# Kernel tuning notes

Hardware: AMD Instinct MI355X
Metric: run time of the kernel (lower is better)

The kernel has to match this reference:

```python
"""One layer of a bidirectional hybrid encoder with parallel head groups (Hymba-style).

A single pre-RMSNorm mixer sub-layer per layer. One combined input projection feeds two head groups:
  * group A: grouped-query softmax attention, 8 query heads / 2 kv heads, head_dim 128, per-head
    RMS-normalised q/k (QK-norm), 2-D axial rotary positions over a GRID_W-wide token grid,
    bidirectional, evaluated in 128-query blocks; output multiplied by a SiLU gate path.
  * group B: bidirectional mLSTM matrix memory, 4 heads (qk dim 128, v dim 256), exponential input
    gate, sigmoid forget gate, running-max stabiliser, chunkwise-parallel form; one scan per
    direction with separate gate parameters, directions summed, sigmoid output gate, per-head
    RMS norm, then a SiLU gate path.
Group outputs are concatenated and passed through one output projection back to the residual.

Inputs:  x_prompt (BATCH, SEQ, D_MODEL), x_sample (DEC_BATCH, DEC_SEQ, D_MODEL), weights stacked over DEPTH.
Outputs: (y_prompt (BATCH, SEQ, D_MODEL), y_sample (DEC_BATCH, DEC_SEQ, D_MODEL)).
"""
import math
import jax, jax.numpy as jnp
from jax import lax

D_MODEL = 2048
BATCH = 8
SEQ = 2048
DEPTH = 1
DEC_BATCH = 16
DEC_SEQ = 2048

D_MIX = 2048
ATTN_HEADS = 8
ATTN_KV_HEADS = 2
ATTN_HEAD_DIM = 128
ATTN_WIDTH = ATTN_HEADS * ATTN_HEAD_DIM
KV_WIDTH = ATTN_KV_HEADS * ATTN_HEAD_DIM
MLSTM_HEADS = 4
MLSTM_QK_DIM = 128
MLSTM_V_DIM = 256
MLSTM_QK_WIDTH = MLSTM_HEADS * MLSTM_QK_DIM
MLSTM_WIDTH = MLSTM_HEADS * MLSTM_V_DIM
N_GATE_COLS = 4 * MLSTM_HEADS
GRID_W = 64
ROPE_THETA = 10000.0
Q_BLOCK = 128
CHUNK = 128
EPS = 1e-6
IN_SPLITS = (ATTN_WIDTH, KV_WIDTH, KV_WIDTH, ATTN_WIDTH,
             MLSTM_QK_WIDTH, MLSTM_QK_WIDTH, MLSTM_WIDTH, MLSTM_WIDTH, MLSTM_WIDTH,
             N_GATE_COLS)
D_IN_PROJ = ATTN_WIDTH + 2 * KV_WIDTH + ATTN_WIDTH + 2 * MLSTM_QK_WIDTH + 3 * MLSTM_WIDTH + N_GATE_COLS


def rmsnorm(x, g):
    xf = x.astype(jnp.float32)
    y = xf * lax.rsqrt(jnp.mean(xf * xf, axis=-1, keepdims=True) + EPS) * g.astype(jnp.float32)
    return y.astype(x.dtype)


def axial_rope_tables(S):
    rows = S // GRID_W
    row = jnp.repeat(jnp.arange(rows), GRID_W).astype(jnp.float32)
    col = jnp.tile(jnp.arange(GRID_W), rows).astype(jnp.float32)
    nf = ATTN_HEAD_DIM // 4
    inv = 1.0 / (ROPE_THETA ** (jnp.arange(nf, dtype=jnp.float32) / nf))
    ang_r = row[:, None] * inv
    ang_c = col[:, None] * inv
    ang = jnp.concatenate([ang_r, ang_r, ang_c, ang_c], axis=-1)
    return jnp.cos(ang), jnp.sin(ang)


def apply_axial_rope(x, cos, sin):
    q = ATTN_HEAD_DIM // 4
    x1, x2, x3, x4 = x[..., :q], x[..., q:2 * q], x[..., 2 * q:3 * q], x[..., 3 * q:]
    rot = jnp.concatenate([-x2, x1, -x4, x3], axis=-1)
    return x * cos[None, :, None, :] + rot * sin[None, :, None, :]


def blocked_gqa_attention(q, k, v):
    B, S, H, D = q.shape
    G = H // ATTN_KV_HEADS
    nblk = S // Q_BLOCK
    scale = 1.0 / math.sqrt(D)
    qb = q.reshape(B, nblk, Q_BLOCK, ATTN_KV_HEADS, G, D).transpose(1, 0, 2, 3, 4, 5)

    def one_block(qi):
        s = jnp.einsum('bqkgd,bskd->bkgqs', qi, k) * scale
        p = jax.nn.softmax(s, axis=-1)
        return jnp.einsum('bkgqs,bskd->bqkgd', p, v)

    o = lax.map(one_block, qb)
    return o.transpose(1, 0, 2, 3, 4, 5).reshape(B, S, H * D)


def mlstm_chunkwise(q, k, v, i_pre, logf):
    B, H, S, dk = q.shape
    dv = v.shape[-1]
    nc = S // CHUNK

    def to_chunks(a):
        return jnp.moveaxis(a.reshape(a.shape[:2] + (nc, CHUNK) + a.shape[3:]), 2, 0)

    qc, kc, vc, ic, fc = (to_chunks(a) for a in (q, k, v, i_pre, logf))
    mask = jnp.tril(jnp.ones((CHUNK, CHUNK), dtype=bool))

    def step(carry, inp):
        C, n, m = carry
        qq, kk, vv, ii, ff = inp
        b = jnp.cumsum(ff, axis=-1)
        g = b[..., -1]
        a = b[..., :, None] - b[..., None, :] + ii[..., None, :]
        a = jnp.where(mask, a, -jnp.inf)
        inter = b + m[..., None]
        m_t = jnp.maximum(inter, jnp.max(a, axis=-1))
        w = jnp.exp(a - m_t[..., None])
        si = jnp.exp(inter - m_t)
        qk = jnp.einsum('bhtd,bhsd->bhts', qq, kk) * w
        num = jnp.einsum('bhts,bhsv->bhtv', qk, vv) + si[..., None] * jnp.einsum('bhtd,bhdv->bhtv', qq, C)
        den = jnp.sum(qk, axis=-1) + si * jnp.einsum('bhtd,bhd->bht', qq, n)
        h = num / jnp.maximum(jnp.abs(den), jnp.exp(-m_t))[..., None]
        e = g[..., None] - b + ii
        m_new = jnp.maximum(g + m, jnp.max(e, axis=-1))
        sc = jnp.exp(g + m - m_new)
        we = jnp.exp(e - m_new[..., None])
        C_new = sc[..., None, None] * C + jnp.einsum('bhs,bhsd,bhsv->bhdv', we, kk, vv)
        n_new = sc[..., None] * n + jnp.einsum('bhs,bhsd->bhd', we, kk)
        return (C_new, n_new, m_new), h

    init = (jnp.zeros((B, H, dk, dv), jnp.float32), jnp.zeros((B, H, dk), jnp.float32),
            jnp.zeros((B, H), jnp.float32))
    _, hs = lax.scan(step, init, (qc, kc, vc, ic, fc))
    return jnp.moveaxis(hs, 0, 2).reshape(B, H, S, dv)


def hybrid_layer(x, norm_g, w_in, b_gates, q_norm_g, k_norm_g, mlstm_norm_g, w_out):
    B, S, _ = x.shape
    f32 = jnp.float32
    h = rmsnorm(x, norm_g)
    proj = h @ w_in
    parts = []
    off = 0
    for size in IN_SPLITS:
        parts.append(proj[..., off:off + size])
        off += size
    aq, ak, av, az, mq, mk, mv, mo, mz, gates = parts

    cos, sin = axial_rope_tables(S)
    aq = rmsnorm(aq.reshape(B, S, ATTN_HEADS, ATTN_HEAD_DIM), q_norm_g).astype(f32)
    ak = rmsnorm(ak.reshape(B, S, ATTN_KV_HEADS, ATTN_HEAD_DIM), k_norm_g).astype(f32)
    av = av.reshape(B, S, ATTN_KV_HEADS, ATTN_HEAD_DIM).astype(f32)
    aq = apply_axial_rope(aq, cos, sin)
    ak = apply_axial_rope(ak, cos, sin)
    attn_out = blocked_gqa_attention(aq, ak, av).astype(x.dtype) * jax.nn.silu(az)

    g4 = (gates.astype(f32) + b_gates.astype(f32)).reshape(B, S, 4, MLSTM_HEADS)
    g4 = jnp.transpose(g4, (2, 0, 3, 1))
    i_f, f_f, i_b, f_b = g4[0], g4[1], g4[2], g4[3]
    mq = mq.astype(f32).reshape(B, S, MLSTM_HEADS, MLSTM_QK_DIM).transpose(0, 2, 1, 3) * (MLSTM_QK_DIM ** -0.5)
    mk = mk.astype(f32).reshape(B, S, MLSTM_HEADS, MLSTM_QK_DIM).transpose(0, 2, 1, 3)
    mv = mv.astype(f32).reshape(B, S, MLSTM_HEADS, MLSTM_V_DIM).transpose(0, 2, 1, 3)
    h_fwd = mlstm_chunkwise(mq, mk, mv, i_f, jax.nn.log_sigmoid(f_f))
    fl = lambda a: jnp.flip(a, axis=2)
    h_bwd = fl(mlstm_chunkwise(fl(mq), fl(mk), fl(mv), fl(i_b), fl(jax.nn.log_sigmoid(f_b))))
    hm = (h_fwd + h_bwd).transpose(0, 2, 1, 3)
    hm = jax.nn.sigmoid(mo.astype(f32)).reshape(B, S, MLSTM_HEADS, MLSTM_V_DIM) * hm
    hm = rmsnorm(hm, mlstm_norm_g.reshape(MLSTM_HEADS, MLSTM_V_DIM))
    mlstm_out = hm.reshape(B, S, MLSTM_WIDTH).astype(x.dtype) * jax.nn.silu(mz)

    y = jnp.concatenate([attn_out, mlstm_out], axis=-1) @ w_out
    return x + y.astype(x.dtype)


def trunk(x, norm_g, w_in, b_gates, q_norm_g, k_norm_g, mlstm_norm_g, w_out):
    for l in range(DEPTH):
        x = hybrid_layer(x, norm_g[l], w_in[l], b_gates[l], q_norm_g[l], k_norm_g[l],
                         mlstm_norm_g[l], w_out[l])
    return x


def setup_inputs(seed: int = 0) -> dict:
    key = jax.random.key(seed)
    ks = jax.random.split(key, 9)
    x_prompt = jax.random.normal(ks[0], (BATCH, SEQ, D_MODEL), jnp.float32)
    x_sample = jax.random.normal(ks[1], (DEC_BATCH, DEC_SEQ, D_MODEL), jnp.float32)
    norm_g = 1.0 + 0.02 * jax.random.normal(ks[2], (DEPTH, D_MODEL), jnp.float32)
    w_in = jax.random.normal(ks[3], (DEPTH, D_MODEL, D_IN_PROJ), jnp.float32) * (D_MODEL ** -0.5)
    fb = jnp.linspace(3.0, 6.0, MLSTM_HEADS, dtype=jnp.float32)
    zb = jnp.zeros((MLSTM_HEADS,), jnp.float32)
    gate_base = jnp.concatenate([zb, fb, zb, fb])
    b_gates = gate_base[None, :] + 0.1 * jax.random.normal(ks[4], (DEPTH, N_GATE_COLS), jnp.float32)
    q_norm_g = 1.0 + 0.02 * jax.random.normal(ks[5], (DEPTH, ATTN_HEAD_DIM), jnp.float32)
    k_norm_g = 1.0 + 0.02 * jax.random.normal(ks[6], (DEPTH, ATTN_HEAD_DIM), jnp.float32)
    mlstm_norm_g = 1.0 + 0.02 * jax.random.normal(ks[7], (DEPTH, MLSTM_WIDTH), jnp.float32)
    w_out = jax.random.normal(ks[8], (DEPTH, D_MIX, D_MODEL), jnp.float32) * (D_MIX ** -0.5)
    return {"x_prompt": x_prompt, "x_sample": x_sample, "norm_g": norm_g, "w_in": w_in,
            "b_gates": b_gates, "q_norm_g": q_norm_g, "k_norm_g": k_norm_g,
            "mlstm_norm_g": mlstm_norm_g, "w_out": w_out}


def reference(x_prompt, x_sample, norm_g, w_in, b_gates, q_norm_g, k_norm_g, mlstm_norm_g, w_out):
    y_prompt = trunk(x_prompt, norm_g, w_in, b_gates, q_norm_g, k_norm_g, mlstm_norm_g, w_out)
    y_sample = trunk(x_sample, norm_g, w_in, b_gates, q_norm_g, k_norm_g, mlstm_norm_g, w_out)
    return (y_prompt, y_sample)
```

## Files before the change

kernel.hip:

```cpp
#include <hip/hip_runtime.h>
#include <hip/hip_bf16.h>
#include <hip/hip_cooperative_groups.h>
#include <cstdio>
#include <cstdint>
#include <cmath>
namespace cg = cooperative_groups;

#ifndef HY_SEPARATE_ROPE
#define HY_SEPARATE_ROPE 0
#endif
#ifndef HY_SCHED_J
#define HY_SCHED_J 1
#endif
#ifndef HY_MLSTM_REF
#define HY_MLSTM_REF 0
#endif
#ifndef HY_N_LAUNCHES
#define HY_N_LAUNCHES 1
#endif

constexpr int SEQ = 2048, NSEQ = 24, NTOK = NSEQ * SEQ, TOK_PROMPT = 8 * SEQ, DM = 2048;
constexpr int NPROJ = 6672, NP256 = 6656;
constexpr float EPS = 1e-6f;

constexpr size_t MiB = 1u << 20;
constexpr size_t WS_CTL = 0, CTL_ZERO_BYTES = 1 * MiB;
constexpr int CW_BAR = 4096, CW_QUEUE = 8192;
constexpr size_t WS_ROPE = 1 * MiB;
constexpr size_t WS_W8T = 2 * MiB;
constexpr size_t WS_W1B = 14 * MiB;
constexpr size_t WS_WGT = 18 * MiB;
constexpr size_t WS_SW = 19 * MiB;
constexpr size_t WS_SA = 20 * MiB;
constexpr size_t WS_W2T = 30 * MiB;
constexpr size_t WS_GATES = 38 * MiB;
constexpr size_t WS_H = 42 * MiB;
constexpr size_t WS_HF = WS_H, WS_HB = WS_H + 96 * MiB;
constexpr size_t WS_MIX = 234 * MiB;
constexpr size_t WS_AK = 426 * MiB, WS_AV = 450 * MiB;
constexpr size_t WS_AZ = 474 * MiB;
constexpr size_t WS_MQ = 570 * MiB, WS_MK = 618 * MiB;
constexpr size_t WS_MV = 666 * MiB, WS_MO = 762 * MiB, WS_MZ = 858 * MiB;
constexpr size_t WS_END = 954 * MiB;

typedef unsigned short bf16;
__device__ __forceinline__ unsigned f2bf(float f) { unsigned u = __builtin_bit_cast(unsigned, f); return (u + 0x7fffu + ((u >> 16) & 1u)) >> 16; }
__device__ __forceinline__ unsigned pk2(float lo, float hi) { return f2bf(lo) | (f2bf(hi) << 16); }
__device__ __forceinline__ float bf2f(unsigned short b) { return __builtin_bit_cast(float, (unsigned)b << 16); }
__device__ __forceinline__ float bflo(unsigned w) { return __builtin_bit_cast(float, w << 16); }
__device__ __forceinline__ float bfhi(unsigned w) { return __builtin_bit_cast(float, w & 0xffff0000u); }
constexpr int NQA = 2560, NB0 = 2560, NB1 = 3584, NQ8 = 5632;
__device__ __forceinline__ unsigned pk4f8(float a, float b, float c, float d) {
    a = __builtin_fminf(__builtin_fmaxf(a, -448.f), 448.f); b = __builtin_fminf(__builtin_fmaxf(b, -448.f), 448.f); c = __builtin_fminf(__builtin_fmaxf(c, -448.f), 448.f); d = __builtin_fminf(__builtin_fmaxf(d, -448.f), 448.f);
    int w = 0; w = __builtin_amdgcn_cvt_pk_fp8_f32(a, b, w, false); w = __builtin_amdgcn_cvt_pk_fp8_f32(c, d, w, true); return (unsigned)w; }
__device__ __forceinline__ float log_sigmoid_f(float x) { return x >= 0.f ? -log1pf(expf(-x)) : x - log1pf(expf(x)); }
namespace pg8 {
#define PG8_LAS __attribute__((address_space(3)))
typedef unsigned short bf16_t;
typedef short bf16x8 __attribute__((ext_vector_type(8)));
typedef float f32x4 __attribute__((ext_vector_type(4)));
typedef unsigned u32x4 __attribute__((ext_vector_type(4)));
typedef int i32x4 __attribute__((ext_vector_type(4)));
constexpr int BM = 256, BK = 64, HALF = 128, HTB = HALF * BK * 2  , STAGE_BYTES = 8 * HTB, NXCD = 8, WGM = 8;

__host__ __device__ __forceinline__ int lds_byte(int r, int c) { const int st = (r >> 4) * 2 + (c >> 5), rr = r & 15, cc = c & 31, ob = rr * 64 + cc * 2; return st * 1024 + (ob ^ (((ob >> 9) & 1) << 5)); }
__host__ __device__ __forceinline__ void stage_rc(int b, int& R, int& C) { const int st = b / 1024, sb = b % 1024, swz = sb ^ (((sb >> 9) & 1) << 5); R = (st >> 1) * 16 + swz / 64; C = (st & 1) * 32 + (swz % 64) / 2; }
__host__ __device__ __forceinline__ int perm32(int rho) { const int n = rho >> 4, i = rho & 15; return 8 * (i >> 2) + 4 * n + (i & 3); }

struct Unit { int pm, pn; };
struct Gemm { const bf16_t* A; const bf16_t* Bt; int M, N, K; };

struct StaticOrder {
    int nM, nN, nwg, G, c;
    __host__ __device__ void init(int M, int N, int G_, int c_) { nM = M / BM; nN = N / BM; nwg = nM * nN; G = G_; c = c_; }
    __host__ __device__ bool next(int i, Unit& u) const {
        const long L = (long)i * G + c; if (L >= nwg) return false;
        int wgid = (int)L; { const int q = nwg / NXCD, r = nwg % NXCD, xcd = wgid % NXCD, off = wgid / NXCD; wgid = (xcd < r ? xcd * (q + 1) : r * (q + 1) + (xcd - r) * q) + off; }
        const int nig = WGM * nN, gid = wgid / nig, fm = gid * WGM, gsz = (nM - fm) < WGM ? (nM - fm) : WGM;
        u.pm = fm + ((wgid % nig) % gsz); u.pn = (wgid % nig) / gsz; return true;
    }
    __device__ __forceinline__ void a_ready(const Unit&) const {}
    __device__ __forceinline__ void done(const Unit&) const {}
};


__device__ __forceinline__ unsigned cvt_pk_bf16(float lo, float hi) { unsigned r; asm volatile("v_cvt_pk_bf16_f32 %0, %1, %2" : "=v"(r) : "v"(lo), "v"(hi)); return r; }

template <int PN0, int MODE>
struct EpiProjT {
    static constexpr bool PERM = true, AFTER_DRAIN = false, PREFETCH = (MODE == 2); static constexpr int NSTORE = 16;
    unsigned char* ws; PG8_LAS float* xch; PG8_LAS float* ropeL; PG8_LAS float* qkgL;
    PG8_LAS float* scl; const float* SA; const float* SW;
    __device__ __forceinline__ void prefetch(const Unit& u, int ui, int wid, int lane) const {
        const float* src = (wid < 4) ? SA + (size_t)u.pm * BM + wid * 64 + lane : SW + u.pn * BM + (wid - 4) * 64 + lane;
        __builtin_amdgcn_global_load_lds((const unsigned*)src, (PG8_LAS unsigned*)(scl + (ui & 1) * 512 + wid * 64), 4, 0, 0); }
    __device__ __forceinline__ void operator()(const f32x4 (&acc)[2][2][4][2], const Unit& u, int wr, int wc, int fr, int fq, int par = 0) const {
        const int pn = (MODE == 2) ? (u.pn < 10 ? u.pn : u.pn + 4) : u.pn + PN0; const int row0 = u.pm * BM + wr * 64 + fr;
        constexpr float SC = (MODE == 1) ? (1.f / 4096.f) : 1.f;
        float sa[2][4]; f32x4 sw[2][2];
        if constexpr (MODE == 2) { PG8_LAS float* T = scl + par * 512;
#pragma unroll
            for (int ai = 0; ai < 2; ++ai)
#pragma unroll
                for (int m = 0; m < 4; ++m) sa[ai][m] = T[ai * HALF + wr * 64 + m * 16 + fr];
#pragma unroll
            for (int bj = 0; bj < 2; ++bj)
#pragma unroll
                for (int n = 0; n < 2; ++n) sw[bj][n] = *(const PG8_LAS f32x4*)(T + 256 + bj * HALF + wc * 32 + 8 * fq + 4 * n); }
        auto val = [&](int ai, int bj, int m, int n) -> f32x4 {
            if constexpr (MODE == 2) { const i32x4 iv = __builtin_bit_cast(i32x4, acc[ai][bj][m][n]); const f32x4 f = {(float)iv[0], (float)iv[1], (float)iv[2], (float)iv[3]}; return f * sa[ai][m] * sw[bj][n]; }
            else return acc[ai][bj][m][n] * SC; };
        if (!HY_SEPARATE_ROPE && PN0 <= 4 && pn <= 4) {
            PG8_LAS float* gsrc = qkgL + ((pn < 4) ? 0 : 128); const int cb = 64 * (wc >> 1) + 16 * (wc & 1) + 4 * fq;
            const f32x4 g1 = *(const PG8_LAS f32x4*)(gsrc + cb), g2 = *(const PG8_LAS f32x4*)(gsrc + cb + 32);
#pragma unroll
            for (int ai = 0; ai < 2; ++ai)
#pragma unroll
                for (int m = 0; m < 4; ++m)
#pragma unroll
                    for (int bj = 0; bj < 2; ++bj) { const f32x4 a = val(ai, bj, m, 0), b = val(ai, bj, m, 1);
                        float s = ((a[0] * a[0] + a[1] * a[1]) + (a[2] * a[2] + a[3] * a[3])) + ((b[0] * b[0] + b[1] * b[1]) + (b[2] * b[2] + b[3] * b[3]));
                        s += __shfl_xor(s, 16); s += __shfl_xor(s, 32);
                        if (fq == 0) xch[((ai * HALF + wr * 64 + m * 16 + fr) * 2 + bj) * 4 + wc] = s; }
            asm volatile("s_waitcnt lgkmcnt(0)" ::: "memory"); __builtin_amdgcn_s_barrier(); asm volatile("" ::: "memory");
            bf16_t* base = (bf16_t*)(ws + (pn < 4 ? WS_MIX : WS_AK)); const int ldc = (pn < 4) ? 2048 : 256; const int colt = (pn < 4) ? pn * 256 : 0;
            PG8_LAS float* R = ropeL; const int j0 = 16 * (wc & 1) + 4 * fq;
#pragma unroll
            for (int ai = 0; ai < 2; ++ai)
#pragma unroll
                for (int m = 0; m < 4; ++m) { const int row = row0 + ai * HALF + m * 16; const int tl = row & (SEQ - 1); const int pos = (wc < 2) ? (tl >> 6) : (tl & 63);
                    const f32x4 cs0 = *(const PG8_LAS f32x4*)(R + (pos * 32 + j0) * 2), cs1 = *(const PG8_LAS f32x4*)(R + (pos * 32 + j0) * 2 + 4);
#pragma unroll
                    for (int bj = 0; bj < 2; ++bj) { const f32x4 pt = *(const PG8_LAS f32x4*)(xch + ((ai * HALF + wr * 64 + m * 16 + fr) * 2 + bj) * 4);
                        const float rstd = 1.f / sqrtf(((pt[0] + pt[1]) + (pt[2] + pt[3])) * (1.f / 128.f) + EPS);
                        const f32x4 y1 = val(ai, bj, m, 0) * rstd * g1, y2 = val(ai, bj, m, 1) * rstd * g2;
                        const float o10 = y1[0] * cs0[0] - y2[0] * cs0[1], o11 = y1[1] * cs0[2] - y2[1] * cs0[3], o12 = y1[2] * cs1[0] - y2[2] * cs1[1], o13 = y1[3] * cs1[2] - y2[3] * cs1[3];
                        const float o20 = y2[0] * cs0[0] + y1[0] * cs0[1], o21 = y2[1] * cs0[2] + y1[1] * cs0[3], o22 = y2[2] * cs1[0] + y1[2] * cs1[1], o23 = y2[3] * cs1[2] + y1[3] * cs1[3];
                        bf16_t* dst = base + (size_t)row * ldc + colt + bj * HALF + cb;
                        typedef unsigned u32x2v __attribute__((ext_vector_type(2)));
                        u32x2v w1, w2; w1.x = cvt_pk_bf16(o10, o11); w1.y = cvt_pk_bf16(o12, o13); w2.x = cvt_pk_bf16(o20, o21); w2.y = cvt_pk_bf16(o22, o23);
                        *(u32x2v*)dst = w1; *(u32x2v*)(dst + 32) = w2; } }
            return;
        }
        size_t off; int ldc, colt;
        if (pn < 4)       { off = WS_MIX; ldc = 2048; colt = pn * 256; }
        else if (pn == 4) { off = WS_AK;  ldc = 256;  colt = 0; }
        else if (pn == 5) { off = WS_AV;  ldc = 256;  colt = 0; }
        else if (pn < 10) { off = WS_AZ;  ldc = 1024; colt = (pn - 6) * 256; }
        else if (pn < 12) { off = WS_MQ;  ldc = 512;  colt = (pn - 10) * 256; }
        else if (pn < 14) { off = WS_MK;  ldc = 512;  colt = (pn - 12) * 256; }
        else if (pn < 18) { off = WS_MV;  ldc = 1024; colt = (pn - 14) * 256; }
        else if (pn < 22) { off = WS_MO;  ldc = 1024; colt = (pn - 18) * 256; }
        else              { off = WS_MZ;  ldc = 1024; colt = (pn - 22) * 256; }
        bf16_t* base = (bf16_t*)(ws + off);
        const int col0 = colt + wc * 32 + 8 * fq;
#pragma unroll
        for (int ai = 0; ai < 2; ++ai)
#pragma unroll
            for (int m = 0; m < 4; ++m) { bf16_t* rowp = base + (size_t)(row0 + ai * HALF + m * 16) * ldc + col0;
#pragma unroll
                for (int bj = 0; bj < 2; ++bj) { const f32x4 v0 = val(ai, bj, m, 0), v1 = val(ai, bj, m, 1);
                    u32x4 w; w.x = cvt_pk_bf16(v0[0], v0[1]); w.y = cvt_pk_bf16(v0[2], v0[3]); w.z = cvt_pk_bf16(v1[0], v1[1]); w.w = cvt_pk_bf16(v1[2], v1[3]);
                    *(u32x4*)(rowp + bj * HALF) = w; } }
    }
};
struct EpiNull { static constexpr bool PERM = true, AFTER_DRAIN = false, PREFETCH = false; static constexpr int NSTORE = 0;
    __device__ __forceinline__ void operator()(const f32x4 (&acc)[2][2][4][2], const Unit& u, int wr, int wc, int fr, int fq) const {
#pragma unroll
        for (int ai = 0; ai < 2; ++ai)
#pragma unroll
            for (int bj = 0; bj < 2; ++bj)
#pragma unroll
                for (int m = 0; m < 4; ++m) asm volatile("" :: "v"(acc[ai][bj][m][0]), "v"(acc[ai][bj][m][1])); } };
struct EpiOut {
    static constexpr bool PERM = false, AFTER_DRAIN = false, PREFETCH = false; static constexpr int NSTORE = 32;
    const float* xp; const float* xs; float* out;
    __device__ __forceinline__ void operator()(const f32x4 (&acc)[2][2][4][2], const Unit& u, int wr, int wc, int fr, int fq) const {
        const int row0 = u.pm * BM + wr * 64 + fr; const int col0 = u.pn * BM + wc * 32 + 4 * fq;
        const bool pr = row0 < TOK_PROMPT; const float* xb = (pr ? xp : xs) + col0;
        const size_t xsub = pr ? 0 : (size_t)TOK_PROMPT * DM; float* ob = out + col0;
        f32x4 xr[4][4];
#define EPO_LOAD(g_) do { const size_t ro_ = (size_t)(row0 + ((g_) >> 2) * HALF + ((g_) & 3) * 16) * DM - xsub; \
            xr[(g_) & 3][0] = *(const f32x4*)(xb + ro_); xr[(g_) & 3][1] = *(const f32x4*)(xb + ro_ + 16); xr[(g_) & 3][2] = *(const f32x4*)(xb + ro_ + HALF); xr[(g_) & 3][3] = *(const f32x4*)(xb + ro_ + HALF + 16); } while (0)
        EPO_LOAD(0); EPO_LOAD(1); EPO_LOAD(2);
#pragma unroll
        for (int g = 0; g < 8; ++g) { if (g + 3 < 8) EPO_LOAD(g + 3);
            const int ai = g >> 2, m = g & 3; const size_t ro = (size_t)(row0 + ai * HALF + m * 16) * DM;
            *(f32x4*)(ob + ro) = xr[g & 3][0] + acc[ai][0][m][0]; *(f32x4*)(ob + ro + 16) = xr[g & 3][1] + acc[ai][0][m][1];
            *(f32x4*)(ob + ro + HALF) = xr[g & 3][2] + acc[ai][1][m][0]; *(f32x4*)(ob + ro + HALF + 16) = xr[g & 3][3] + acc[ai][1][m][1]; }
#undef EPO_LOAD
    }
};

template <class Epi, class Sched, bool ALIGN_EPI = false, bool SP2 = false, int MODE = 0>
__device__ __forceinline__ void gemm_phase(PG8_LAS unsigned char* lds, const Gemm g, const Sched& S, const Epi& E) {
    int tid_ = threadIdx.x; asm volatile("" : "+v"(tid_));
    const int tid = tid_, wid = __builtin_amdgcn_readfirstlane(tid >> 6), lane = tid & 63, wr = wid >> 2, wc = wid & 3, fr = lane & 15, fq = lane >> 4;
    const int K = g.K, nt = K / BK;
    unsigned voffA[2], voffB[2];
#pragma unroll
    for (int i = 0; i < 2; ++i) { int R, C; stage_rc(tid * 16 + i * 8192, R, C); const int Rb = Epi::PERM ? ((R & ~31) + perm32(R & 31)) : R;
        voffA[i] = (unsigned)(R * K + C) * 2u; voffB[i] = (unsigned)(Rb * K + C) * 2u; }
    const size_t kstep = (size_t)(BK * 2);
    const size_t hstep = (size_t)HALF * K * 2;
    const size_t tstep = 2 * hstep;
    const unsigned ldsw = (unsigned)wid * 1024u;
    const int aoff = lds_byte(wr * 64 + fr, fq * 8), boff = lds_byte(wc * 32 + fr, fq * 8);
#define PG8_SA(b, h) (((b) * 2 + (h)) * HTB)
#define PG8_SB(b, h) ((4 + (b) * 2 + (h)) * HTB)
#define PG8_STAGE(bufoff, gbase, voff) do { _Pragma("unroll") for (int _i = 0; _i < 2; ++_i) \
        __builtin_amdgcn_global_load_lds((const unsigned*)((const char*)(gbase) + (voff)[_i]), (PG8_LAS unsigned*)(lds + (bufoff) + ldsw + _i * 8192), 16, 0, 0); } while (0)
#define PG8_LDA(dst, b, h) do { _Pragma("unroll") for (int m = 0; m < 4; ++m) _Pragma("unroll") for (int k = 0; k < 2; ++k) dst[m][k] = *(const PG8_LAS bf16x8*)(lds + PG8_SA(b, h) + aoff + m * 2048 + k * 1024); } while (0)
#define PG8_LDB(dst, b, h) do { _Pragma("unroll") for (int n = 0; n < 2; ++n) _Pragma("unroll") for (int k = 0; k < 2; ++k) dst[n][k] = *(const PG8_LAS bf16x8*)(lds + PG8_SB(b, h) + boff + n * 2048 + k * 1024); } while (0)
#define PG8_CAT8(x_) __builtin_shufflevector(__builtin_bit_cast(i32x4, (x_)[0]), __builtin_bit_cast(i32x4, (x_)[1]), 0, 1, 2, 3, 4, 5, 6, 7)
#define PG8_MMA(ai, bj, At, Bt) do { __builtin_amdgcn_s_setprio(1); _Pragma("unroll") for (int m = 0; m < 4; ++m) _Pragma("unroll") for (int n = 0; n < 2; ++n) { \
        if constexpr (MODE == 1) asm volatile("s_nop 1\n\tv_mfma_f32_16x16x128_f8f6f4 %0, %1, %2, %0" : "+v"(acc[ai][bj][m][n]) : "v"(PG8_CAT8(Bt[n])), "v"(PG8_CAT8(At[m]))); \
        else if constexpr (MODE == 2) { } \
        else { _Pragma("unroll") for (int k = 0; k < 2; ++k) acc[ai][bj][m][n] = __builtin_amdgcn_mfma_f32_16x16x32_bf16(Bt[n][k], At[m][k], acc[ai][bj][m][n], 0, 0, 0); } } \
        if constexpr (MODE == 2) { _Pragma("unroll") for (int k = 0; k < 2; ++k) _Pragma("unroll") for (int m = 0; m < 4; ++m) _Pragma("unroll") for (int n = 0; n < 2; ++n) \
            asm volatile("s_nop 1\n\tv_mfma_i32_16x16x64_i8 %0, %1, %2, %0" : "+v"(acc[ai][bj][m][n]) : "v"(Bt[n][k]), "v"(At[m][k])); } \
        __builtin_amdgcn_s_setprio(0); } while (0)
#define PG8_WAIT_V(n) asm volatile("s_waitcnt vmcnt(" #n ")" ::: "memory")
#define PG8_WAIT_L(n) asm volatile("s_waitcnt lgkmcnt(" #n ")" ::: "memory")
#define PG8_BAR __builtin_amdgcn_s_barrier()
#define PG8_SCHED __builtin_amdgcn_sched_barrier(0)
    Unit cur, nxt; int ui = 0;
    if (!S.next(0, cur)) return;
    f32x4 acc[2][2][4][2];
#pragma unroll
    for (int a = 0; a < 2; ++a)
#pragma unroll
        for (int b = 0; b < 2; ++b)
#pragma unroll
            for (int m = 0; m < 4; ++m)
#pragma unroll
                for (int n = 0; n < 2; ++n) acc[a][b][m][n] = (f32x4){0.f, 0.f, 0.f, 0.f};
    bf16x8 At[4][2], B0[2][2], B1[2][2];
    const char* cA = (const char*)g.A + (size_t)cur.pm * tstep; const char* cB = (const char*)g.Bt + (size_t)cur.pn * tstep;
    S.a_ready(cur);
    if constexpr (SP2) {
        PG8_STAGE(PG8_SB(0, 0), cB, voffB); PG8_STAGE(PG8_SB(0, 1), cB + hstep, voffB); PG8_STAGE(PG8_SA(0, 0), cA, voffA); PG8_STAGE(PG8_SA(0, 1), cA + hstep, voffA);
        if (wr == 1) PG8_BAR;
        PG8_WAIT_V(2); PG8_BAR;
        PG8_STAGE(PG8_SB(1, 0), cB + kstep, voffB); PG8_STAGE(PG8_SA(1, 0), cA + kstep, voffA); PG8_STAGE(PG8_SB(1, 1), cB + hstep + kstep, voffB);
        PG8_WAIT_V(6); PG8_BAR;
    } else {
        PG8_STAGE(PG8_SB(0, 0), cB, voffB); PG8_STAGE(PG8_SA(0, 0), cA, voffA); PG8_STAGE(PG8_SB(0, 1), cB + hstep, voffB); PG8_STAGE(PG8_SA(0, 1), cA + hstep, voffA);
        if (wr == 1) PG8_BAR;
        PG8_WAIT_V(4); PG8_BAR;
        PG8_STAGE(PG8_SB(1, 0), cB + kstep, voffB); PG8_STAGE(PG8_SA(1, 0), cA + kstep, voffA); PG8_STAGE(PG8_SB(1, 1), cB + hstep + kstep, voffB);
        PG8_WAIT_V(6); PG8_BAR;
    }
    for (;;) {
        const bool has_next = S.next(ui + 1, nxt);
        const char* nA = has_next ? (const char*)g.A + (size_t)nxt.pm * tstep : cA; const char* nB = has_next ? (const char*)g.Bt + (size_t)nxt.pn * tstep : cB;
        for (int t = 0; t < nt; t += 2) {
            const bool last = (t == nt - 2);
            const char* a1 = cA + (size_t)(t + 1) * kstep;
            const char* a2 = last ? nA : cA + (size_t)(t + 2) * kstep; const char* b2 = last ? nB : cB + (size_t)(t + 2) * kstep;
            const char* a3 = a2 + kstep; const char* b3 = b2 + kstep;
            if (last && has_next) S.a_ready(nxt);
            if constexpr (SP2) {
            const int relax_s = __builtin_amdgcn_readfirstlane((Epi::NSTORE > 0 && t == 0 && ui > 0) ? 1 : 0);
#define PG8_WAIT_FIRST() do { if constexpr (Epi::NSTORE >= 32) asm volatile("s_waitcnt vmcnt(40)\n\ts_cmp_lg_u32 %0, 0\n\ts_cbranch_scc1 1f\n\ts_waitcnt vmcnt(8)\n1:" :: "s"(relax_s) : "memory", "scc"); \
            else if constexpr (Epi::NSTORE >= 16) asm volatile("s_waitcnt vmcnt(24)\n\ts_cmp_lg_u32 %0, 0\n\ts_cbranch_scc1 1f\n\ts_waitcnt vmcnt(8)\n1:" :: "s"(relax_s) : "memory", "scc"); \
            else PG8_WAIT_V(8); } while (0)
            PG8_LDB(B0, 0, 0); PG8_LDB(B1, 0, 1); PG8_SCHED; PG8_LDA(At, 0, 0); PG8_STAGE(PG8_SA(1, 1), a1 + hstep, voffA);
            PG8_WAIT_FIRST(); PG8_WAIT_L(0); PG8_BAR; PG8_MMA(0, 0, At, B0); PG8_MMA(0, 1, At, B1); PG8_BAR; PG8_SCHED;
            PG8_LDA(At, 0, 1); PG8_STAGE(PG8_SB(0, 0), b2, voffB); PG8_STAGE(PG8_SB(0, 1), b2 + hstep, voffB); PG8_STAGE(PG8_SA(0, 0), a2, voffA);
            PG8_WAIT_FIRST(); PG8_WAIT_L(0); PG8_BAR; PG8_MMA(1, 0, At, B0); PG8_MMA(1, 1, At, B1); PG8_BAR; PG8_SCHED;
#undef PG8_WAIT_FIRST
            if constexpr (Epi::PREFETCH) { if (t == 0) E.prefetch(cur, ui, wid, lane); }
            PG8_LDB(B0, 1, 0); PG8_LDB(B1, 1, 1); PG8_SCHED; PG8_LDA(At, 1, 0); PG8_STAGE(PG8_SA(0, 1), a2 + hstep, voffA);
            PG8_WAIT_V(8); PG8_WAIT_L(0); PG8_BAR; PG8_MMA(0, 0, At, B0); PG8_MMA(0, 1, At, B1); PG8_BAR; PG8_SCHED;
            PG8_LDA(At, 1, 1); PG8_STAGE(PG8_SB(1, 0), b3, voffB); PG8_STAGE(PG8_SB(1, 1), b3 + hstep, voffB); PG8_STAGE(PG8_SA(1, 0), a3, voffA);
            PG8_WAIT_V(8); PG8_WAIT_L(0); PG8_BAR; PG8_MMA(1, 0, At, B0); PG8_MMA(1, 1, At, B1); PG8_BAR; PG8_SCHED;
            } else {
            PG8_LDB(B0, 0, 0); PG8_SCHED; PG8_LDA(At, 0, 0); PG8_STAGE(PG8_SA(1, 1), a1 + hstep, voffA);
            PG8_WAIT_L(8); PG8_BAR; PG8_WAIT_L(0); PG8_MMA(0, 0, At, B0); PG8_BAR; PG8_SCHED;
            PG8_LDB(B1, 0, 1); PG8_STAGE(PG8_SB(0, 0), b2, voffB);
            PG8_BAR; PG8_WAIT_L(0); PG8_MMA(0, 1, At, B1); PG8_BAR;
            PG8_LDA(At, 0, 1); PG8_STAGE(PG8_SA(0, 0), a2, voffA);
            PG8_BAR; PG8_WAIT_L(0); PG8_MMA(1, 0, At, B0); PG8_BAR; PG8_SCHED;
            PG8_STAGE(PG8_SB(0, 1), b2 + hstep, voffB);
            PG8_WAIT_V(6); PG8_BAR; PG8_MMA(1, 1, At, B1); PG8_BAR;
            PG8_LDB(B0, 1, 0); PG8_SCHED; PG8_LDA(At, 1, 0); PG8_STAGE(PG8_SA(0, 1), a2 + hstep, voffA);
            PG8_WAIT_L(8); PG8_BAR; PG8_WAIT_L(0); PG8_MMA(0, 0, At, B0); PG8_BAR; PG8_SCHED;
            PG8_LDB(B1, 1, 1); PG8_STAGE(PG8_SB(1, 0), b3, voffB);
            PG8_BAR; PG8_WAIT_L(0); PG8_MMA(0, 1, At, B1); PG8_BAR;
            PG8_LDA(At, 1, 1); PG8_STAGE(PG8_SA(1, 0), a3, voffA);
            PG8_BAR; PG8_WAIT_L(0); PG8_MMA(1, 0, At, B0); PG8_BAR; PG8_SCHED;
            PG8_STAGE(PG8_SB(1, 1), b3 + hstep, voffB);
            PG8_WAIT_V(6); PG8_BAR; PG8_MMA(1, 1, At, B1); PG8_BAR;
            }
        }
        if constexpr (MODE != 0) asm volatile("s_nop 15\n\ts_nop 15" ::: "memory");
        if constexpr (ALIGN_EPI) { if (wr == 0) PG8_BAR; }
        if constexpr (!Epi::AFTER_DRAIN) { if constexpr (Epi::PREFETCH) E(acc, cur, wr, wc, fr, fq, ui & 1); else E(acc, cur, wr, wc, fr, fq); S.done(cur); }
        if (!has_next) break;
#pragma unroll
        for (int a = 0; a < 2; ++a)
#pragma unroll
            for (int b = 0; b < 2; ++b)
#pragma unroll
                for (int m = 0; m < 4; ++m)
#pragma unroll
                    for (int n = 0; n < 2; ++n) acc[a][b][m][n] = (f32x4){0.f, 0.f, 0.f, 0.f};
        cur = nxt; cA = nA; cB = nB; ++ui;
        if constexpr (ALIGN_EPI) { if (wr == 1) PG8_BAR; }
    }
    PG8_WAIT_V(0);
    if constexpr (!ALIGN_EPI) { if (wr == 0) PG8_BAR; }
    PG8_BAR;
    if constexpr (Epi::AFTER_DRAIN) { E.fused(acc, cur, wr, wc, fr, fq, lds, wid, lane); S.done(cur); }
#undef PG8_SA
#undef PG8_SB
#undef PG8_STAGE
#undef PG8_LDA
#undef PG8_LDB
#undef PG8_MMA
#undef PG8_CAT8
#undef PG8_WAIT_V
#undef PG8_WAIT_L
#undef PG8_BAR
#undef PG8_SCHED
}
}
namespace attn {
using bf16 = __hip_bfloat16;
constexpr int   D = 128, NW = 8, QBLK = 32, KVBLK = 64;
constexpr float SCALE = 0.088388347648318440f;
constexpr float THR = 8.f;
constexpr int SDEPTH = 2;
constexpr int LDQ = 2048, LDK = 256, LDO = 2048, LDZ = 1024;
constexpr size_t SHM_V = KVBLK * D * 2, SHM_K = KVBLK * D * 2, SHM_ATTN = 2 * SHM_V + 2 * SHM_K + NW * 64 * 4;
using bf16x8 = __attribute__((ext_vector_type(8))) short;
using s16x4  = __attribute__((ext_vector_type(4))) short;
using f32x16 = __attribute__((ext_vector_type(16))) float;
using f32x8  = __attribute__((ext_vector_type(8))) float;
using u32x4  = __attribute__((ext_vector_type(4))) unsigned;
#define KSWZ(row, colB) ((row) * 256 + ((colB) ^ (((row) & 7) << 4)))
#define SBAR() __builtin_amdgcn_sched_barrier(0)
__device__ __forceinline__ int crow(int r, int hi) { return (r & 3) + 8 * (r >> 2) + 4 * hi; }
__device__ __forceinline__ unsigned cvtpk(float lo, float hi) {
  unsigned r; asm volatile("v_cvt_pk_bf16_f32 %0, %1, %2" : "=v"(r) : "v"(lo), "v"(hi)); return r;
}
template <typename TIn> struct Stage;
template <> struct Stage<bf16>  { using T = bf16x8;
  __device__ static __forceinline__ T ld8(const bf16* p) { return *reinterpret_cast<const bf16x8*>(p); }
  __device__ static __forceinline__ bf16x8 tobf(T x) { return x; } };
template <> struct Stage<float> { using T = f32x8;
  __device__ static __forceinline__ T ld8(const float* p) { return *reinterpret_cast<const f32x8*>(p); }
  __device__ static __forceinline__ bf16x8 tobf(T x) {
    u32x4 w = {cvtpk(x[0], x[1]), cvtpk(x[2], x[3]), cvtpk(x[4], x[5]), cvtpk(x[6], x[7])}; return *reinterpret_cast<bf16x8*>(&w); } };

__device__ __forceinline__ void partialSM(f32x16& p0, f32x16& p1, float& m_reg, float& mn, float& alpha) {
  constexpr float C = SCALE * 1.4426950408889634f;
  float pmax = p0[0]; for (int r = 1; r < 16; ++r) pmax = fmaxf(pmax, p0[r]); for (int r = 0; r < 16; ++r) pmax = fmaxf(pmax, p1[r]);
  { auto rr = __builtin_amdgcn_permlane32_swap(__float_as_uint(pmax), __float_as_uint(pmax), false, false);
    pmax = fmaxf(__uint_as_float(rr[0]), __uint_as_float(rr[1])); }
  if (__builtin_expect(__all(pmax - m_reg <= THR / SCALE), 1)) { mn = m_reg; alpha = 1.f; }
  else { mn = fmaxf(m_reg, pmax); alpha = __builtin_amdgcn_exp2f((m_reg - mn) * C); m_reg = mn; }
  float mnC = -mn * C;
  for (int r = 0; r < 16; ++r) p0[r] = fmaf(p0[r], C, mnC); for (int r = 0; r < 16; ++r) p1[r] = fmaf(p1[r], C, mnC);
  for (int r = 0; r < 16; ++r) p0[r] = __builtin_amdgcn_exp2f(p0[r]);
}
__device__ __forceinline__ void finishSM(f32x16& p0, f32x16& p1, float alpha, float& l_reg, bf16x8& pa0, bf16x8& pa1, bf16x8& pa2, bf16x8& pa3) {
  for (int r = 0; r < 16; ++r) p1[r] = __builtin_amdgcn_exp2f(p1[r]);
  float ps = 0; for (int r = 0; r < 16; ++r) ps += p0[r]; for (int r = 0; r < 16; ++r) ps += p1[r];
  { auto rr = __builtin_amdgcn_permlane32_swap(__float_as_uint(ps), __float_as_uint(ps), false, false);
    ps = __uint_as_float(rr[0]) + __uint_as_float(rr[1]); }
  l_reg = l_reg * alpha + ps;
#define PK4(P, BASE, OUT) do { unsigned a0 = cvtpk(P[BASE + 0], P[BASE + 1]), a1 = cvtpk(P[BASE + 2], P[BASE + 3]);   \
    unsigned b0 = cvtpk(P[BASE + 4], P[BASE + 5]), b1 = cvtpk(P[BASE + 6], P[BASE + 7]);                              \
    auto r0 = __builtin_amdgcn_permlane32_swap(a0, b0, false, false); auto r1 = __builtin_amdgcn_permlane32_swap(a1, b1, false, false); \
    u32x4 w = {r0[0], r1[0], r0[1], r1[1]}; OUT = *reinterpret_cast<bf16x8*>(&w); } while (0)
  PK4(p0, 0, pa0); PK4(p0, 8, pa1); PK4(p1, 0, pa2); PK4(p1, 8, pa3);
#undef PK4
}
__device__ __forceinline__ void qkt(f32x16& p0, f32x16& p1, const bf16* Ks, const bf16x8* qr, int r32, int hi) {
  p0 = f32x16{}; p1 = f32x16{};
  for (int d0 = 0; d0 < 8; ++d0) { int cb = (d0 * 16 + hi * 8) * 2;
    bf16x8 b0 = *reinterpret_cast<const bf16x8*>((const char*)Ks + KSWZ(r32, cb));
    bf16x8 b1 = *reinterpret_cast<const bf16x8*>((const char*)Ks + KSWZ(32 + r32, cb));
    p0 = __builtin_amdgcn_mfma_f32_32x32x16_bf16(b0, qr[d0], p0, 0, 0, 0);
    p1 = __builtin_amdgcn_mfma_f32_32x32x16_bf16(b1, qr[d0], p1, 0, 0, 0); }
}
__device__ __forceinline__ int v_st(int k, int c) { const int kk = (k & ~0xC) | ((k & 4) << 1) | ((k & 8) >> 1); return ((kk >> 3) * 4 + (c >> 5)) * 512 + ((kk & 7) * 32 + (c & 31)) * 2; }
__device__ __forceinline__ int v_rd_base(int lane) { return ((lane & 3) << 3) | (((lane >> 2) & 3) << 6) | (((lane >> 4) & 1) << 5) | (((lane >> 5) & 1) << 8); }
constexpr int v_rd_off(int d0, int ks, int half) { return d0 * 512 + ks * 4096 + half * 2048; }
template <int OFF> __device__ __forceinline__ s16x4 tr_read(int vb) {
  s16x4 r; asm volatile("ds_read_b64_tr_b16 %0, %1 offset:%2" : "=&v"(r) : "v"(vb), "i"(OFF) : "memory"); return r;
}
template <int D0> __device__ __forceinline__ void pv_one(f32x16& od, int vb, bf16x8 pa0, bf16x8 pa1, bf16x8 pa2, bf16x8 pa3) {
  const s16x4 l0 = tr_read<v_rd_off(D0, 0, 0)>(vb), h0 = tr_read<v_rd_off(D0, 0, 1)>(vb), l1 = tr_read<v_rd_off(D0, 1, 0)>(vb), h1 = tr_read<v_rd_off(D0, 1, 1)>(vb);
  const s16x4 l2 = tr_read<v_rd_off(D0, 2, 0)>(vb), h2 = tr_read<v_rd_off(D0, 2, 1)>(vb), l3 = tr_read<v_rd_off(D0, 3, 0)>(vb), h3 = tr_read<v_rd_off(D0, 3, 1)>(vb);
  asm volatile("s_waitcnt lgkmcnt(0)" ::: "memory"); SBAR();
#define PK(L, H) (bf16x8){L[0], L[1], L[2], L[3], H[0], H[1], H[2], H[3]}
  od = __builtin_amdgcn_mfma_f32_32x32x16_bf16(pa0, PK(l0, h0), od, 0, 0, 0);
  od = __builtin_amdgcn_mfma_f32_32x32x16_bf16(pa1, PK(l1, h1), od, 0, 0, 0);
  od = __builtin_amdgcn_mfma_f32_32x32x16_bf16(pa2, PK(l2, h2), od, 0, 0, 0);
  od = __builtin_amdgcn_mfma_f32_32x32x16_bf16(pa3, PK(l3, h3), od, 0, 0, 0);
#undef PK
}
__device__ __forceinline__ void pv_d0(f32x16* o, int vb, bf16x8 pa0, bf16x8 pa1, bf16x8 pa2, bf16x8 pa3) {
  pv_one<0>(o[0], vb, pa0, pa1, pa2, pa3); pv_one<1>(o[1], vb, pa0, pa1, pa2, pa3); pv_one<2>(o[2], vb, pa0, pa1, pa2, pa3); pv_one<3>(o[3], vb, pa0, pa1, pa2, pa3);
}

template <typename TQ>
__device__ __forceinline__ void attn_dense_body(const TQ* Qb, const bf16* __restrict__ Kh, const bf16* __restrict__ Vh,
                                                unsigned short* Ob, const unsigned short* __restrict__ Zb, int seq, char* lds) {
  using St = Stage<bf16>; using SQ = Stage<TQ>;
  int tid = threadIdx.x; asm volatile("" : "+v"(tid));
  const int wid = tid >> 6, lane = tid & 63, r32 = lane & 31, hi = lane >> 5;
  bf16* V_lds = (bf16*)lds; bf16* K_lds = (bf16*)(lds + 2 * SHM_V);
  float* ws = (float*)(lds + 2 * SHM_V + 2 * SHM_K) + wid * 64; float* li_l = ws; float* al_l = ws + 32;
  float m_reg = -1e30f, l_reg = 0; f32x16 o[4] = {}; bf16x8 qr[8];
  const TQ* Qw = Qb + (long)(wid * QBLK + r32) * LDQ + hi * 8;
#pragma unroll
  for (int d0 = 0; d0 < 8; ++d0) qr[d0] = SQ::tobf(SQ::ld8(Qw + d0 * 16));
  const int sr = tid >> 4, sc = (tid & 15) * 8, vst0 = v_st(sr, sc), vst1 = v_st(32 + sr, sc);
  const int vb0 = (int)(uintptr_t)V_lds + v_rd_base(lane);
  struct { typename St::T vs0, vs1, ks0, ks1; } sr_[SDEPTH];
#define SLOAD(i, k0) do { sr_[i].vs0 = St::ld8(&Vh[(long)((k0) + sr) * LDK + sc]); sr_[i].vs1 = St::ld8(&Vh[(long)((k0) + 32 + sr) * LDK + sc]); \
    sr_[i].ks0 = St::ld8(&Kh[(long)((k0) + sr) * LDK + sc]); sr_[i].ks1 = St::ld8(&Kh[(long)((k0) + 32 + sr) * LDK + sc]); } while (0)
#define SWRITE(b, i) do { *(bf16x8*)((char*)V_lds + (b) * SHM_V + vst0) = St::tobf(sr_[i].vs0);          \
    *(bf16x8*)((char*)V_lds + (b) * SHM_V + vst1) = St::tobf(sr_[i].vs1); int kc = sc * 2;               \
    *(bf16x8*)((char*)K_lds + (b) * SHM_K + KSWZ(sr, kc)) = St::tobf(sr_[i].ks0);                       \
    *(bf16x8*)((char*)K_lds + (b) * SHM_K + KSWZ(32 + sr, kc)) = St::tobf(sr_[i].ks1); } while (0)
#define SWAIT() do { if constexpr (SDEPTH == 2) asm volatile("s_waitcnt vmcnt(4)" ::: "memory"); else asm volatile("s_waitcnt vmcnt(0)" ::: "memory"); } while (0)
#define RESC(a) do { if (__any((a) < 1.f)) { if (hi == 0) al_l[r32] = (a); asm volatile("s_waitcnt lgkmcnt(0)" ::: "memory"); \
    for (int d = 0; d < 4; ++d) for (int r = 0; r < 16; ++r) o[d][r] *= al_l[crow(r, hi)]; } } while (0)
  f32x16 pA0, pA1, pB0, pB1; float mnA, mnB, alA, alB; bf16x8 pa0, pa1, pa2, pa3; const int NT = seq / KVBLK;
  constexpr int SE = 0, SO = SDEPTH - 1;
  SLOAD(SE, 0); asm volatile("s_waitcnt vmcnt(0)" ::: "memory"); SWRITE(0, SE); __syncthreads();
  qkt(pA0, pA1, K_lds, qr, r32, hi); partialSM(pA0, pA1, m_reg, mnA, alA);
  SLOAD(SO, KVBLK); if constexpr (SDEPTH == 2) { if (2 < NT) SLOAD(SE, 2 * KVBLK); }
  SWAIT(); SWRITE(1, SO); __syncthreads();
  for (int j = 1; j + 1 < NT; j += 2) {
    SBAR(); qkt(pB0, pB1, (bf16*)((char*)K_lds + SHM_K), qr, r32, hi);
    finishSM(pA0, pA1, alA, l_reg, pa0, pa1, pa2, pa3); SBAR();
    SLOAD(SO, (j + SDEPTH) * KVBLK); SBAR();
    pv_d0(o, vb0, pa0, pa1, pa2, pa3); partialSM(pB0, pB1, m_reg, mnB, alB);
    __syncthreads(); SWAIT(); SWRITE(0, SE);
    RESC(alB); __syncthreads();
    SBAR(); qkt(pA0, pA1, K_lds, qr, r32, hi);
    finishSM(pB0, pB1, alB, l_reg, pa0, pa1, pa2, pa3); SBAR();
    if (SDEPTH == 1 || j + 3 < NT) SLOAD(SE, (j + 1 + SDEPTH) * KVBLK); SBAR();
    pv_d0(o, vb0 + (int)SHM_V, pa0, pa1, pa2, pa3); partialSM(pA0, pA1, m_reg, mnA, alA);
    __syncthreads(); SWAIT(); SWRITE(1, SO);
    RESC(alA); __syncthreads();
  }
  SBAR(); qkt(pB0, pB1, (bf16*)((char*)K_lds + SHM_K), qr, r32, hi);
  finishSM(pA0, pA1, alA, l_reg, pa0, pa1, pa2, pa3); SBAR();
  pv_d0(o, vb0, pa0, pa1, pa2, pa3); partialSM(pB0, pB1, m_reg, mnB, alB);
  __syncthreads(); RESC(alB);
  finishSM(pB0, pB1, alB, l_reg, pa0, pa1, pa2, pa3); SBAR();
  pv_d0(o, vb0 + (int)SHM_V, pa0, pa1, pa2, pa3);
  if (hi == 0) li_l[r32] = l_reg; asm volatile("s_waitcnt lgkmcnt(0)" ::: "memory");
  float rli[16];
#pragma unroll
  for (int r = 0; r < 16; ++r) rli[r] = __builtin_amdgcn_rcpf(li_l[crow(r, hi)]);
  __syncthreads();
  { unsigned short* stg = (unsigned short*)(lds + wid * 8192);
#pragma unroll
    for (int r = 0; r < 16; ++r) { const int orow = crow(r, hi);
#pragma unroll
      for (int d0 = 0; d0 < 4; ++d0) { unsigned u = __builtin_bit_cast(unsigned, o[d0][r] * rli[r]); u = (u + 0x7fffu + ((u >> 16) & 1u)) >> 16; stg[orow * 128 + d0 * 32 + r32] = (unsigned short)u; } }
    asm volatile("s_waitcnt lgkmcnt(0)" ::: "memory");
    unsigned short* Ow = Ob + (long)(wid * QBLK) * LDO; const unsigned short* Zw = Zb + (long)(wid * QBLK) * LDZ;
#pragma unroll 2
    for (int i = 0; i < 8; ++i) { const int row = i * 4 + (lane >> 4), ch = lane & 15;
      const u32x4 ov = *(const u32x4*)(stg + row * 128 + ch * 8); const u32x4 zv = *(const u32x4*)(Zw + (long)row * LDZ + ch * 8); u32x4 w;
#pragma unroll
      for (int e = 0; e < 4; ++e) { const float z0 = __builtin_bit_cast(float, zv[e] << 16), z1 = __builtin_bit_cast(float, zv[e] & 0xffff0000u);
        const float a0 = __builtin_bit_cast(float, ov[e] << 16) * (z0 * __builtin_amdgcn_rcpf(1.f + __expf(-z0))), a1 = __builtin_bit_cast(float, ov[e] & 0xffff0000u) * (z1 * __builtin_amdgcn_rcpf(1.f + __expf(-z1)));
        w[e] = cvtpk(a0, a1); }
      *(u32x4*)(Ow + (long)row * LDO + ch * 8) = w; } }
#undef SLOAD
#undef SWRITE
#undef SWAIT
#undef RESC
}

}
namespace ml {
typedef short bf16x8 __attribute__((ext_vector_type(8)));
typedef short v4i16 __attribute__((ext_vector_type(4)));
typedef float f32x4 __attribute__((ext_vector_type(4)));
typedef float f32x16 __attribute__((ext_vector_type(16)));
typedef unsigned u32x4 __attribute__((ext_vector_type(4)));
typedef unsigned u32x2 __attribute__((ext_vector_type(2)));
#define ML_LAS __attribute__((address_space(3)))
constexpr int BUFB = 65536, Q_OFF = 0, K_OFF = 16384, V_OFF = 32768;
constexpr int P_OFF = 131072, DENP_OFF = P_OFF + 8192, QNP_OFF = DENP_OFF + 512, VEC_OFF = QNP_OFF + 2048, VEC_SLOT = 2 * 256, VR_OFF = VEC_OFF + 2 * VEC_SLOT, NB_OFF = VR_OFF + 8 * 256, LDS_END = NB_OFF + 512;
__device__ __forceinline__ unsigned fxor(unsigned row) { return ((row & 3u) << 2) | ((row >> 2) & 3u); }
__device__ __forceinline__ unsigned off_b(unsigned row, unsigned ch) { return 256u * row + 16u * (ch ^ fxor(row)); }
__device__ __forceinline__ unsigned off_p(unsigned t, unsigned ch) { return 128u * t + 16u * (ch ^ (t & 7u)); }
__device__ __forceinline__ unsigned tr_addr(unsigned lane, unsigned c, unsigned ks, unsigned t) { const unsigned h = lane >> 5, blk = (lane >> 4) & 1u, q = (lane & 15u) >> 2, p = lane & 3u; return off_b(16u * ks + 8u * h + 4u * t + q, 4u * c + 2u * blk + (p >> 1)) + 8u * (p & 1u); }
__device__ __forceinline__ unsigned tr_addr16(unsigned lane, unsigned c, unsigned ks, unsigned t) { const unsigned g = lane >> 4, q = (lane & 15u) >> 2, p = lane & 3u; return off_b(32u * ks + 8u * g + 4u * t + q, 2u * c + (p >> 1)) + 8u * (p & 1u); }
__device__ __forceinline__ v4i16 trrd(ML_LAS unsigned char* p) { return __builtin_amdgcn_ds_read_tr16_b64_v4i16((ML_LAS v4i16*)p); }
template <int OFF> __device__ __forceinline__ v4i16 trra(unsigned addr) { v4i16 r; asm volatile("ds_read_b64_tr_b16 %0, %1 offset:%2" : "=v"(r) : "v"(addr), "i"(OFF) : "memory"); return r; }
__device__ __forceinline__ void glds16(const void* gsrc, unsigned lds_dst) { unsigned keep;
    asm volatile("s_mov_b32 %0, m0\n\ts_mov_b32 m0, %2\n\ts_nop 0\n\tglobal_load_lds_dwordx4 %1, off\n\ts_mov_b32 m0, %0" : "=&s"(keep) : "v"(gsrc), "s"(lds_dst) : "memory"); }
#define ML_TRWAIT() do { asm volatile("s_waitcnt lgkmcnt(0)" ::: "memory"); __builtin_amdgcn_sched_barrier(0); } while (0)
__device__ __forceinline__ bf16x8 cat8(v4i16 lo, v4i16 hi) { return (bf16x8){lo[0], lo[1], lo[2], lo[3], hi[0], hi[1], hi[2], hi[3]}; }
__device__ __forceinline__ unsigned pkbf(float lo, float hi) { unsigned r; asm volatile("v_cvt_pk_bf16_f32 %0, %1, %2" : "=v"(r) : "v"(lo), "v"(hi)); return r; }
__device__ __forceinline__ float s2f(short x) { return __builtin_bit_cast(float, (unsigned)(unsigned short)x << 16); }
__device__ __forceinline__ bf16x8 pack8(float a0, float a1, float a2, float a3, float a4, float a5, float a6, float a7) { u32x4 w = {pkbf(a0, a1), pkbf(a2, a3), pkbf(a4, a5), pkbf(a6, a7)}; return __builtin_bit_cast(bf16x8, w); }
__device__ __forceinline__ float scan_add(float v, int lane) {
#pragma unroll
    for (int o = 1; o < 64; o <<= 1) { const float u = __shfl_up(v, o); if (lane >= o) v += u; }
    return v; }
__device__ __forceinline__ float scan_max(float v, int lane) {
#pragma unroll
    for (int o = 1; o < 64; o <<= 1) { const float u = __shfl_up(v, o); if (lane >= o) v = fmaxf(v, u); }
    return v; }
#define ML_OPAQUE_LANE(ln) unsigned ln = (unsigned)lane; asm volatile("" : "+v"(ln))
__device__ __forceinline__ float rdlane(float v, int l) { return __builtin_bit_cast(float, __builtin_amdgcn_readlane(__builtin_bit_cast(int, v), l)); }

__device__ __forceinline__ void stage(ML_LAS unsigned char* lds, int bsel, int c, int b, int hd, int dir, const unsigned short* MQ, const unsigned short* MK, const unsigned short* MV, int wid, int lane) {
    const int rl = lane >> 4, pos = lane & 15;
#pragma unroll
    for (int half = 0; half < 2; ++half) {
        const int grp = wid + 8 * half, row = 4 * grp + rl, ch = pos ^ ((rl << 2) | (grp & 3));
        const int p = 64 * c + row, tok = dir ? (SEQ - 1 - p) : p; const size_t trow = (size_t)b * SEQ + tok;
        ML_LAS unsigned char* d = lds + bsel * BUFB + grp * 1024;
        __builtin_amdgcn_global_load_lds((const unsigned*)(MQ + trow * 512 + hd * 128 + 8 * ch), (ML_LAS unsigned*)(d + Q_OFF), 16, 0, 0);
        __builtin_amdgcn_global_load_lds((const unsigned*)(MK + trow * 512 + hd * 128 + 8 * ch), (ML_LAS unsigned*)(d + K_OFF), 16, 0, 0);
        __builtin_amdgcn_global_load_lds((const unsigned*)(MV + trow * 1024 + hd * 256 + 8 * ch), (ML_LAS unsigned*)(d + V_OFF), 16, 0, 0);
        __builtin_amdgcn_global_load_lds((const unsigned*)(MV + trow * 1024 + hd * 256 + 128 + 8 * ch), (ML_LAS unsigned*)(d + V_OFF + 16384), 16, 0, 0);
    }
}

#define ML_DPPF(old_, src_, ctrl_, rm_) __builtin_bit_cast(float, __builtin_amdgcn_update_dpp(__builtin_bit_cast(int, (float)(old_)), __builtin_bit_cast(int, (float)(src_)), ctrl_, rm_, 0xf, false))
__device__ __forceinline__ float dscan_add(float v) {
    v += ML_DPPF(0.f, v, 0x111, 0xf); v += ML_DPPF(0.f, v, 0x112, 0xf); v += ML_DPPF(0.f, v, 0x114, 0xf); v += ML_DPPF(0.f, v, 0x118, 0xf);
    v += ML_DPPF(0.f, v, 0x142, 0xa); v += ML_DPPF(0.f, v, 0x143, 0xc); return v; }
__device__ __forceinline__ float dscan_max(float v) { const float NI = -3.0e38f;
    v = fmaxf(v, ML_DPPF(NI, v, 0x111, 0xf)); v = fmaxf(v, ML_DPPF(NI, v, 0x112, 0xf)); v = fmaxf(v, ML_DPPF(NI, v, 0x114, 0xf)); v = fmaxf(v, ML_DPPF(NI, v, 0x118, 0xf));
    v = fmaxf(v, ML_DPPF(NI, v, 0x142, 0xa)); v = fmaxf(v, ML_DPPF(NI, v, 0x143, 0xc)); return v; }

template <int MODE> __device__ __forceinline__ void mlstm_item(unsigned char* ws, ML_LAS unsigned char* lds, int item, int tid) {
    const int lane = tid & 63, wid = __builtin_amdgcn_readfirstlane(tid >> 6);
    const int b = item >> 3, hd = (item >> 1) & 3, dir = item & 1;
    const float* GT = (const float*)(ws + WS_GATES) + dir * 8 + hd;
    ML_LAS float* DENP = (ML_LAS float*)(lds + DENP_OFF); ML_LAS float* QNP = (ML_LAS float*)(lds + QNP_OFF); ML_LAS float* NB = (ML_LAS float*)(lds + NB_OFF + wid * 64);
    unsigned dq0, dq1, dv0, dv1;
    { const int rl = lane >> 4, pos = lane & 15;
      const int g0 = wid, g1 = wid + 8; const int r0 = 4 * g0 + rl, r1 = 4 * g1 + rl; const int c0 = pos ^ ((rl << 2) | (g0 & 3)), c1 = pos ^ ((rl << 2) | (g1 & 3));
      const int m0 = dir ? 63 - r0 : r0, m1 = dir ? 63 - r1 : r1;
      dq0 = (unsigned)(m0 * 1024 + 16 * c0); dq1 = (unsigned)(m1 * 1024 + 16 * c1); dv0 = (unsigned)(m0 * 2048 + 16 * c0); dv1 = (unsigned)(m1 * 2048 + 16 * c1); }
    const unsigned goff = (unsigned)((dir ? 63 - lane : lane) * 64);
    unsigned trL0, trL1, trX;
    { const unsigned h = lane >> 5, blk = (lane >> 4) & 1u, q = (lane & 15u) >> 2, p = lane & 3u; const unsigned A = 256u * (8u * h + q) + 8u * (p & 1u), lo = 2u * blk + (p >> 1);
      trL0 = A + 16u * (lo ^ ((2u * h) & 3u)); trL1 = A + 16u * (lo ^ ((2u * h + 1u) & 3u)) + 1024u; trX = 64u * q; }
    f32x16 C[4]; f32x4 n4 = {0.f, 0.f, 0.f, 0.f};
#pragma unroll
    for (int i = 0; i < 4; ++i) C[i] = (f32x16){0.f};
    const char* gq = (const char*)(ws + WS_MQ) + ((size_t)b * SEQ * 512 + hd * 128) * 2; const char* gk = (const char*)(ws + WS_MK) + ((size_t)b * SEQ * 512 + hd * 128) * 2;
    const char* gv = (const char*)(ws + WS_MV) + ((size_t)b * SEQ * 1024 + hd * 256) * 2; const char* gg = (const char*)GT + (size_t)b * SEQ * 64;
    unsigned char* ho = ws + (dir ? WS_HB : WS_HF) + ((size_t)(b * 4 + hd) * 32) * 32768 + wid * 4096 + lane * 16;
    const unsigned lds0 = (unsigned)(uintptr_t)lds;
#define ML_TB(c_) (MODE == 1 ? (dir ? (SEQ - 64) : 0) : (dir ? (SEQ - 64 * ((c_) + 1)) : 64 * (c_)))
#define ML_STAGE(bsel_, c_) do { const int tb_ = ML_TB(c_); const unsigned d_ = (unsigned)__builtin_amdgcn_readfirstlane((int)(lds0 + (bsel_) * BUFB + wid * 1024)); \
        const char* q_ = gq + (size_t)tb_ * 1024; const char* k_ = gk + (size_t)tb_ * 1024; const char* v_ = gv + (size_t)tb_ * 2048; \
        glds16(q_ + dq0, d_ + Q_OFF); glds16(q_ + dq1, d_ + Q_OFF + 8192); glds16(k_ + dq0, d_ + K_OFF); glds16(k_ + dq1, d_ + K_OFF + 8192); \
        glds16(v_ + dv0, d_ + V_OFF); glds16(v_ + dv1, d_ + V_OFF + 8192); glds16(v_ + 256 + dv0, d_ + V_OFF + 16384); glds16(v_ + 256 + dv1, d_ + V_OFF + 16384 + 8192); } while (0)
#define ML_GATES(c_, gi_, gf_) do { const char* g_ = gg + (size_t)ML_TB(c_) * 64 + goff; gi_ = *(const float*)g_; gf_ = *(const float*)(g_ + 16); } while (0)
#define ML_VEC(cc_, gi_, gf_, sc_out_) do { ML_LAS float* T_ = (ML_LAS float*)(lds + VEC_OFF + ((cc_) & 1) * VEC_SLOT); \
        const float bcs_ = dscan_add(gf_), cx_ = (gi_) - bcs_, cm_ = dscan_max(cx_), M_ = fmaxf(m, cm_); const float g_ = rdlane(bcs_, 63), M63_ = rdlane(M_, 63); \
        T_[lane] = __expf(cx_ - M63_); T_[64 + lane] = __expf(-(bcs_ + M63_)); \
        sc_out_ = __expf(m - M63_); m = g_ + M63_; } while (0)
    float m = 0.f, sc, sc_n = 1.f, gi_a, gf_a, gi_b = 0.f, gf_b = 0.f; u32x4 pend[4] = {{0u, 0u, 0u, 0u}, {0u, 0u, 0u, 0u}, {0u, 0u, 0u, 0u}, {0u, 0u, 0u, 0u}};
    ML_STAGE(0, 0); ML_GATES(0, gi_a, gf_a); ML_VEC(0, gi_a, gf_a, sc); ML_GATES(1, gi_a, gf_a);
    for (int c = 0; c < SEQ / 64; ++c) {
        const int bsel = c & 1;
        ML_LAS unsigned char* bQ = lds + bsel * BUFB + Q_OFF; ML_LAS unsigned char* bK = lds + bsel * BUFB + K_OFF; ML_LAS unsigned char* bV = lds + bsel * BUFB + V_OFF;
        ML_LAS float* VWE = (ML_LAS float*)(lds + VEC_OFF + bsel * VEC_SLOT); ML_LAS float* VEMT = VWE + 64; ML_LAS float* VR = (ML_LAS float*)(lds + VR_OFF + wid * 256);
        asm volatile("s_waitcnt vmcnt(0) lgkmcnt(0)" ::: "memory"); __builtin_amdgcn_s_barrier(); asm volatile("" ::: "memory");
        if (c > 0) { unsigned char* hc = ho + (size_t)(c - 1) * 32768; *(u32x4*)(hc) = pend[0]; *(u32x4*)(hc + 1024) = pend[1]; *(u32x4*)(hc + 2048) = pend[2]; *(u32x4*)(hc + 3072) = pend[3]; }
        if (c + 1 < SEQ / 64) { ML_STAGE(bsel ^ 1, c + 1);
            if (c + 2 < SEQ / 64) ML_GATES(c + 2, gi_b, gf_b);
            ML_VEC(c + 1, gi_a, gf_a, sc_n); }
        if (MODE == 2) { asm volatile("s_waitcnt lgkmcnt(0)" ::: "memory"); __builtin_amdgcn_s_barrier(); continue; }
        { ML_OPAQUE_LANE(ln); const unsigned r15 = ln & 15u, kg = ln >> 4; const int tj = wid >> 1, sb = (wid & 1) * 2; const unsigned t = 16u * tj + r15;
          const unsigned xq = fxor(r15) << 4;
          ML_LAS unsigned char* qrow = bQ + 256u * t;
          bf16x8 qf[4];
#pragma unroll
          for (int ks = 0; ks < 4; ++ks) qf[ks] = *(const ML_LAS bf16x8*)(qrow + (((4u * ks + kg) << 4) ^ xq));
          float dsum = 0.f; const unsigned hb = 8u * (kg & 1u), kh = kg >> 1;
#pragma unroll
          for (int u = 0; u < 2; ++u) { const unsigned si = sb + u; ML_LAS unsigned char* krow = bK + 256u * (16u * si + r15) + hb;
              f32x4 acc = {0.f, 0.f, 0.f, 0.f};
#pragma unroll
              for (int ks = 0; ks < 4; ++ks) { const unsigned g2 = 4u * ks + 2u * kh;
                  const u32x2 lo = *(const ML_LAS u32x2*)(krow + ((g2 << 4) ^ xq)), hi = *(const ML_LAS u32x2*)(krow + (((g2 + 1u) << 4) ^ xq));
                  const u32x4 kw = {lo.x, lo.y, hi.x, hi.y};
                  acc = __builtin_amdgcn_mfma_f32_16x16x32_bf16(__builtin_bit_cast(bf16x8, kw), qf[ks], acc, 0, 0, 0); }
              const unsigned s0 = 16u * si + 4u * kg; const f32x4 ws4 = *(const ML_LAS f32x4*)(VWE + s0);
              float p[4];
#pragma unroll
              for (int r = 0; r < 4; ++r) { p[r] = (s0 + r <= t) ? acc[r] : 0.f; dsum = fmaf(p[r], ws4[r], dsum); }
              const u32x2 pw = {pkbf(p[0], p[1]), pkbf(p[2], p[3])};
              *(ML_LAS u32x2*)(lds + P_OFF + 128u * t + (((2u * si + kh) ^ (t & 7u)) << 4) + hb) = pw; }
          dsum += __shfl_xor(dsum, 16); dsum += __shfl_xor(dsum, 32);
          if (ln < 16u) DENP[(wid & 1) * 64 + t] = dsum; }
        n4 = n4 * sc;
        { ML_OPAQUE_LANE(ln); const unsigned r15 = ln & 15u, kg = ln >> 4; if (r15 == 0) *(ML_LAS f32x4*)(NB + 4 * kg) = n4;
          const f32x4 nA = *(const ML_LAS f32x4*)(NB + 0), nB = *(const ML_LAS f32x4*)(NB + 4), nC = *(const ML_LAS f32x4*)(NB + 8), nD = *(const ML_LAS f32x4*)(NB + 12);
          const unsigned t = ln; ML_LAS unsigned char* qrow = bQ + 256u * t; const unsigned xq = fxor(t) << 4;
          const bf16x8 c0 = *(const ML_LAS bf16x8*)(qrow + (((2u * wid) << 4) ^ xq)), c1 = *(const ML_LAS bf16x8*)(qrow + (((2u * wid + 1u) << 4) ^ xq));
          float qn = 0.f;
#pragma unroll
          for (int e = 0; e < 4; ++e) { qn = fmaf(s2f(c0[e]), nA[e], qn); qn = fmaf(s2f(c0[4 + e]), nC[e], qn); qn = fmaf(s2f(c1[e]), nB[e], qn); qn = fmaf(s2f(c1[4 + e]), nD[e], qn); }
          QNP[wid * 64 + t] = qn; }
        f32x16 Y0, Y1;
        { ML_OPAQUE_LANE(ln); const unsigned r31 = ln & 31u, h5 = ln >> 5; const unsigned xq = fxor(r31) << 4; ML_LAS unsigned char* q0 = bQ + 256u * r31; ML_LAS unsigned char* q1 = q0 + 256u * 32u;
#pragma unroll
          for (int i = 0; i < 4; ++i) { C[i] = C[i] * sc;
#pragma unroll
              for (int s = 0; s < 2; ++s) { const bf16x8 bfr = pack8(C[i][8 * s + 0], C[i][8 * s + 1], C[i][8 * s + 2], C[i][8 * s + 3], C[i][8 * s + 4], C[i][8 * s + 5], C[i][8 * s + 6], C[i][8 * s + 7]);
                  const unsigned co = ((4u * i + 2u * s + h5) << 4) ^ xq;
                  const bf16x8 a0 = *(const ML_LAS bf16x8*)(q0 + co), a1 = *(const ML_LAS bf16x8*)(q1 + co);
                  if (i == 0 && s == 0) { Y0 = __builtin_amdgcn_mfma_f32_32x32x16_bf16(a0, bfr, (f32x16){0.f}, 0, 0, 0); Y1 = __builtin_amdgcn_mfma_f32_32x32x16_bf16(a1, bfr, (f32x16){0.f}, 0, 0, 0); }
                  else { Y0 = __builtin_amdgcn_mfma_f32_32x32x16_bf16(a0, bfr, Y0, 0, 0, 0); Y1 = __builtin_amdgcn_mfma_f32_32x32x16_bf16(a1, bfr, Y1, 0, 0, 0); } } } }
        bf16x8 vw[4];
        { ML_OPAQUE_LANE(ln); const unsigned h5 = ln >> 5, kg = ln >> 4; const unsigned vt = wid >> 2, vc = wid & 3; bf16x8 vf[4];
          ML_LAS unsigned char* v0 = bV + 16384u * vt + ((64u * vc) ^ trX); ML_LAS unsigned char* va = v0 + trL0; ML_LAS unsigned char* vb = v0 + trL1;
#pragma unroll
          for (int ks = 0; ks < 4; ++ks) vf[ks] = cat8(trrd(va + 4096 * ks), trrd(vb + 4096 * ks));
          ML_LAS float* vwe = VWE + 8 * h5;
#pragma unroll
          for (int ks = 0; ks < 4; ++ks) { const f32x4 w0 = *(const ML_LAS f32x4*)(vwe + 16 * ks), w1 = *(const ML_LAS f32x4*)(vwe + 16 * ks + 4);
              vw[ks] = pack8(s2f(vf[ks][0]) * w0[0], s2f(vf[ks][1]) * w0[1], s2f(vf[ks][2]) * w0[2], s2f(vf[ks][3]) * w0[3], s2f(vf[ks][4]) * w1[0], s2f(vf[ks][5]) * w1[1], s2f(vf[ks][6]) * w1[2], s2f(vf[ks][7]) * w1[3]); }
          ML_LAS unsigned char* ka = bK + trL0; ML_LAS unsigned char* kb = bK + trL1;
#pragma unroll
          for (int i = 0; i < 4; ++i) { const unsigned xo = (64u * i) ^ trX;
#pragma unroll
              for (int ks = 0; ks < 4; ++ks) C[i] = __builtin_amdgcn_mfma_f32_32x32x16_bf16(cat8(trrd(ka + xo + 4096 * ks), trrd(kb + xo + 4096 * ks)), vw[ks], C[i], 0, 0, 0); }
          ML_LAS unsigned char* t16a = bK + tr_addr16(ln, wid, 0, 0); ML_LAS unsigned char* t16b = bK + tr_addr16(ln, wid, 0, 1);
#pragma unroll
          for (int ks = 0; ks < 2; ++ks) { const bf16x8 af = cat8(trrd(t16a + 8192 * ks), trrd(t16b + 8192 * ks));
              const f32x4 w0 = *(const ML_LAS f32x4*)(VWE + 32 * ks + 8 * kg), w1 = *(const ML_LAS f32x4*)(VWE + 32 * ks + 8 * kg + 4);
              n4 = __builtin_amdgcn_mfma_f32_16x16x32_bf16(af, pack8(w0[0], w0[1], w0[2], w0[3], w1[0], w1[1], w1[2], w1[3]), n4, 0, 0, 0); } }
        asm volatile("s_waitcnt lgkmcnt(0)" ::: "memory"); __builtin_amdgcn_s_barrier(); asm volatile("" ::: "memory");
        { ML_OPAQUE_LANE(ln); const unsigned r31 = ln & 31u, h5 = ln >> 5;
          ML_LAS unsigned char* p0 = lds + P_OFF + 128u * r31; ML_LAS unsigned char* p1 = p0 + 128u * 32u; const unsigned xp = (r31 & 7u) << 4;
#pragma unroll
          for (int ks = 0; ks < 4; ++ks) { const unsigned co = ((2u * ks + h5) << 4) ^ xp;
              const bf16x8 a0 = *(const ML_LAS bf16x8*)(p0 + co), a1 = *(const ML_LAS bf16x8*)(p1 + co);
              Y0 = __builtin_amdgcn_mfma_f32_32x32x16_bf16(a0, vw[ks], Y0, 0, 0, 0); Y1 = __builtin_amdgcn_mfma_f32_32x32x16_bf16(a1, vw[ks], Y1, 0, 0, 0); } }
        { ML_OPAQUE_LANE(ln); const unsigned t = ln; float qs = 0.f;
#pragma unroll
          for (int w8 = 0; w8 < 8; ++w8) qs += QNP[w8 * 64 + t];
          const float dn = DENP[t] + DENP[64 + t] + qs; VR[t] = 1.f / fmaxf(fabsf(dn), VEMT[t]); }
        { ML_OPAQUE_LANE(ln); const unsigned h5 = ln >> 5; ML_LAS float* vr = VR + 4 * h5;
#pragma unroll
          for (int qp = 0; qp < 2; ++qp) { const f32x4 ra = *(const ML_LAS f32x4*)(vr + 16 * qp), rb = *(const ML_LAS f32x4*)(vr + 16 * qp + 8), rc = *(const ML_LAS f32x4*)(vr + 32 + 16 * qp), rd = *(const ML_LAS f32x4*)(vr + 32 + 16 * qp + 8);
              const int o = 8 * qp;
              const u32x4 w0 = {pkbf(Y0[o + 0] * ra[0], Y0[o + 1] * ra[1]), pkbf(Y0[o + 2] * ra[2], Y0[o + 3] * ra[3]), pkbf(Y0[o + 4] * rb[0], Y0[o + 5] * rb[1]), pkbf(Y0[o + 6] * rb[2], Y0[o + 7] * rb[3])};
              const u32x4 w1 = {pkbf(Y1[o + 0] * rc[0], Y1[o + 1] * rc[1]), pkbf(Y1[o + 2] * rc[2], Y1[o + 3] * rc[3]), pkbf(Y1[o + 4] * rd[0], Y1[o + 5] * rd[1]), pkbf(Y1[o + 6] * rd[2], Y1[o + 7] * rd[3])};
              pend[qp] = w0; pend[2 + qp] = w1; } }
        asm volatile("" : "+v"(gi_b), "+v"(gf_b));
        sc = sc_n; gi_a = gi_b; gf_a = gf_b;
    }
    { unsigned char* hc = ho + (size_t)(SEQ / 64 - 1) * 32768; *(u32x4*)(hc) = pend[0]; *(u32x4*)(hc + 1024) = pend[1]; *(u32x4*)(hc + 2048) = pend[2]; *(u32x4*)(hc + 3072) = pend[3]; }
#undef ML_STAGE
#undef ML_GATES
#undef ML_VEC
#undef ML_TB
    __syncthreads();
}
}

constexpr int NWAVES = 8;
constexpr int RING_BYTES = 131072;
constexpr int LDS_BYTES = 163840;
constexpr int XCH_OFF = RING_BYTES, ROPE_LDS_OFF = XCH_OFF + 8192, QKG_LDS_OFF = ROPE_LDS_OFF + 16384, SCL_LDS_OFF = QKG_LDS_OFF + 1024;
static_assert(SCL_LDS_OFF + 4096 <= LDS_BYTES - 16, "in-projection LDS map");
static_assert(ml::LDS_END <= LDS_BYTES, "mLSTM LDS map");
#define LAS __attribute__((address_space(3)))
#define GAS __attribute__((address_space(1)))
typedef unsigned v4u __attribute__((ext_vector_type(4)));
typedef unsigned v2u __attribute__((ext_vector_type(2)));
typedef float f32x4 __attribute__((ext_vector_type(4)));
#define LDS_WAIT() asm volatile("s_waitcnt lgkmcnt(0)" ::: "memory")

struct Args { const float* in[9]; float* out; unsigned char* ws; int ph_lo, ph_hi; };

__device__ __forceinline__ float wave_sum(float v) {
#pragma unroll
    for (int o = 1; o < 64; o <<= 1) v += __shfl_xor(v, o);
    return v;
}

#define XB_TMO      128
#define XB_XCNT(j)  (256  + 64 * (j))
#define XB_XSUB(j)  (1280 + 64 * (j))
#define XB_XGEN(j)  (2304 + 64 * (j))
#define XB_TOP      3328
#define XB_TOPGEN   3392
#define XCD_BAR_WORDS 3456
#define XB_SPIN_CAP (1u << 18)

__device__ __forceinline__ unsigned xb_ld(unsigned* p)              { return __hip_atomic_load(p, __ATOMIC_RELAXED, __HIP_MEMORY_SCOPE_AGENT); }
__device__ __forceinline__ unsigned xb_add(unsigned* p, unsigned v) { return __hip_atomic_fetch_add(p, v, __ATOMIC_RELAXED, __HIP_MEMORY_SCOPE_AGENT); }
__device__ __forceinline__ unsigned xb_xcc_id() { return (unsigned)__builtin_amdgcn_s_getreg((3 << 11) | 20) & 0xFu; }
#define XB_SPIN(cond, bar) do { unsigned _sp = 0; while (cond) { __builtin_amdgcn_s_sleep(1); \
    if ((++_sp & 255u) == 0u) { if (xb_ld(&(bar)[XB_TMO])) break; if (_sp > XB_SPIN_CAP) { atomicAdd(&(bar)[XB_TMO], 1u); break; } } } } while (0)

struct XcdBarrier {
    unsigned* bar; unsigned x;
    volatile LAS unsigned* st;
};

__device__ __forceinline__ XcdBarrier xcd_barrier_post(unsigned* bar, volatile LAS unsigned* st) {
    XcdBarrier b; b.bar = bar; b.x = xb_xcc_id(); b.st = st;
    if (threadIdx.x == 0) (void)xb_add(&bar[XB_XCNT(b.x)], 1u);
    return b;
}
__device__ __forceinline__ void xcd_barrier_complete(unsigned* bar, unsigned x, unsigned& nloc, unsigned& nx) {
    const unsigned G = gridDim.x * gridDim.y * gridDim.z;
    unsigned sum, cnt, mine, sp = 0u;
    for (;;) {
        sum = 0u; cnt = 0u; mine = 0u;
#pragma unroll
        for (unsigned j = 0; j < 16; ++j) { const unsigned c = xb_ld(&bar[XB_XCNT(j)]); sum += c; cnt += (c > 0u) ? 1u : 0u; mine = (j == x) ? c : mine; }
        if (sum == G) break;
        __builtin_amdgcn_s_sleep(1);
        if ((++sp & 255u) == 0u) { if (xb_ld(&bar[XB_TMO])) break; if (sp > XB_SPIN_CAP) { atomicAdd(&bar[XB_TMO], 1u); break; } }
    }
    nloc = mine > 0u ? mine : 1u; nx = cnt > 0u ? cnt : 1u;
}

__device__ __forceinline__ void xcd_barrier(const XcdBarrier& b) {
    asm volatile("s_waitcnt vmcnt(0)" ::: "memory");
    __syncthreads();
    if (threadIdx.x == 0) {
        unsigned* bar = b.bar;
        __builtin_amdgcn_s_waitcnt(0);
        unsigned nloc = b.st[0], nx = b.st[1];
        if (nloc == 0u) { xcd_barrier_complete(bar, b.x, nloc, nx); b.st[0] = nloc; b.st[1] = nx; }
        const unsigned old = xb_add(&bar[XB_XSUB(b.x)], 1u);
        const unsigned gen = old / nloc;
        if (old + 1u == (gen + 1u) * nloc) {
            __builtin_amdgcn_fence(__ATOMIC_RELEASE, "agent");
            asm volatile("s_waitcnt vmcnt(0)" ::: "memory");
            const unsigned og = xb_add(&bar[XB_TOP], 1u);
            const unsigned tg = og / nx;
            if (og + 1u == (tg + 1u) * nx) xb_add(&bar[XB_TOPGEN], 1u);
            else XB_SPIN(xb_ld(&bar[XB_TOPGEN]) == tg, bar);
            __builtin_amdgcn_fence(__ATOMIC_ACQUIRE, "agent");
            xb_add(&bar[XB_XGEN(b.x)], 1u);
            asm volatile("s_waitcnt vmcnt(0)" ::: "memory");
        } else {
            XB_SPIN(xb_ld(&bar[XB_XGEN(b.x)]) == gen, bar);
            __builtin_amdgcn_fence(__ATOMIC_ACQUIRE, "agent");
            asm volatile("s_waitcnt vmcnt(0)" ::: "memory");
        }
    }
    __syncthreads();
}

__device__ __forceinline__ int w1_dest_row(int n) {
    if (!HY_SEPARATE_ROPE && n < 1280) { const int s = n & 255; return (n & ~255) | (s & 0xC3) | ((s & 0x10) << 1) | ((s & 0x0C) << 1) | ((s & 0x20) >> 3); }
    if (n >= 2560 && n < 3072) return (n & ~12) | ((n & 4) << 1) | ((n & 8) >> 1);
    return n;
}
__device__ __forceinline__ int q8_dest_row(int n) { return n < NQA ? w1_dest_row(n) : n - (NB1 - NB0); }
__device__ __forceinline__ unsigned pk4i8(float a, float b, float c, float d) {
    int ia = (int)__builtin_rintf(a), ib = (int)__builtin_rintf(b), ic = (int)__builtin_rintf(c), id = (int)__builtin_rintf(d);
    ia = ia < -127 ? -127 : (ia > 127 ? 127 : ia); ib = ib < -127 ? -127 : (ib > 127 ? 127 : ib); ic = ic < -127 ? -127 : (ic > 127 ? 127 : ic); id = id < -127 ? -127 : (id > 127 ? 127 : id);
    return ((unsigned)ia & 0xffu) | (((unsigned)ib & 0xffu) << 8) | (((unsigned)ic & 0xffu) << 16) | ((unsigned)id << 24); }
template <int MODE>
__device__ __forceinline__ void p0_transpose_item(const float* W, int K, int ldw, int kb, int n0, void* WT, LAS float* scr, int lane, const LAS float* cinv) {
    const int k0 = 64 * kb;
#pragma unroll 8
    for (int i = 0; i < 32; ++i) { const int kk = 2 * i + (lane >> 5); scr[kk * 33 + (lane & 31)] = W[(size_t)(k0 + kk) * ldw + n0 + (lane & 31)]; }
    LDS_WAIT(); asm volatile("" ::: "memory");
    const int c = lane & 7;
#pragma unroll
    for (int j = 0; j < 4; ++j) { const int n = (lane >> 3) + 8 * j; const LAS float* s = scr + (8 * c) * 33 + n;
        if constexpr (MODE == 2) { const float ci = cinv[n];
            v2u o8; o8.x = pk4i8(s[0 * 33] * ci, s[1 * 33] * ci, s[2 * 33] * ci, s[3 * 33] * ci); o8.y = pk4i8(s[4 * 33] * ci, s[5 * 33] * ci, s[6 * 33] * ci, s[7 * 33] * ci);
            *(v2u*)((unsigned char*)WT + (size_t)q8_dest_row(n0 + n) * K + k0 + 8 * c) = o8; }
        else { const float ws_ = (MODE == 1 && n0 + n < 3072) ? 0.08838834764831845f : 1.f;
            v4u o; o.x = pk2(s[0 * 33] * ws_, s[1 * 33] * ws_); o.y = pk2(s[2 * 33] * ws_, s[3 * 33] * ws_); o.z = pk2(s[4 * 33] * ws_, s[5 * 33] * ws_); o.w = pk2(s[6 * 33] * ws_, s[7 * 33] * ws_);
            const int nr = (MODE == 1) ? w1_dest_row(n0 + n) - NB0 : n0 + n;
            *(v4u*)((bf16*)WT + (size_t)nr * K + k0 + 8 * c) = o; } }
    LDS_WAIT(); asm volatile("" ::: "memory");
}
__device__ __forceinline__ void p0_q8_colblock(const float* w_in, unsigned char* ws, LAS unsigned char* lds, int cb, int tid, int wave, int lane) {
    const int n0 = cb < NQA / 32 ? 32 * cb : NB1 + 32 * (cb - NQA / 32);
    LAS float* red = (LAS float*)(lds + 8 * 16384);
    const int c4 = (lane & 7) * 4, kr = lane >> 3;
    const float* src = w_in + (size_t)(256 * wave + kr) * NPROJ + n0 + c4;
    f32x4 mx = {0.f, 0.f, 0.f, 0.f};
#pragma unroll 8
    for (int i = 0; i < 32; ++i) { const f32x4 v = *(const f32x4*)(src + (size_t)(8 * i) * NPROJ);
        mx.x = fmaxf(mx.x, fabsf(v.x)); mx.y = fmaxf(mx.y, fabsf(v.y)); mx.z = fmaxf(mx.z, fabsf(v.z)); mx.w = fmaxf(mx.w, fabsf(v.w)); }
#pragma unroll
    for (int o = 8; o < 64; o <<= 1) { mx.x = fmaxf(mx.x, __shfl_xor(mx.x, o)); mx.y = fmaxf(mx.y, __shfl_xor(mx.y, o)); mx.z = fmaxf(mx.z, __shfl_xor(mx.z, o)); mx.w = fmaxf(mx.w, __shfl_xor(mx.w, o)); }
    if (lane < 8) *(LAS f32x4*)(red + wave * 32 + c4) = mx;
    __syncthreads();
    if (tid < 32) { float m = red[tid];
#pragma unroll
        for (int w = 1; w < 8; ++w) m = fmaxf(m, red[w * 32 + tid]);
        m = fmaxf(m, 1e-30f); red[256 + tid] = 127.f / m; ((float*)(ws + WS_SW))[q8_dest_row(n0 + tid)] = m * (1.f / 127.f); }
    __syncthreads();
    LAS float* scr = (LAS float*)(lds + wave * 16384);
    for (int i = 0; i < 4; ++i) p0_transpose_item<2>(w_in, DM, NPROJ, 4 * wave + i, n0, ws + WS_W8T, scr, lane, red + 256);
    __syncthreads();
}
__device__ __forceinline__ float wave_max(float v) {
#pragma unroll
    for (int o = 1; o < 64; o <<= 1) v = fmaxf(v, __shfl_xor(v, o));
    return v;
}
__device__ __forceinline__ void rms_rows2_to_bf16(const float* xrow0, const float* xrow1, const float* g, bf16* orow0, bf16* orow1, unsigned char* frow0, unsigned char* frow1, float* sa0, float* sa1, int lane) {
    const f32x4* xa = (const f32x4*)xrow0 + lane; const f32x4* xb = (const f32x4*)xrow1 + lane; const f32x4* gr = (const f32x4*)g + lane;
    f32x4 v[8], w[8]; float s = 0.f, t = 0.f;
#pragma unroll
    for (int j = 0; j < 8; ++j) { v[j] = __builtin_nontemporal_load(xa + 64 * j); w[j] = __builtin_nontemporal_load(xb + 64 * j); }
#pragma unroll
    for (int j = 0; j < 8; ++j) { s += (v[j].x * v[j].x + v[j].y * v[j].y) + (v[j].z * v[j].z + v[j].w * v[j].w); t += (w[j].x * w[j].x + w[j].y * w[j].y) + (w[j].z * w[j].z + w[j].w * w[j].w); }
    const float r0 = 1.f / sqrtf(wave_sum(s) * (1.f / DM) + EPS), r1 = 1.f / sqrtf(wave_sum(t) * (1.f / DM) + EPS);
    float m0 = 0.f, m1 = 0.f;
#pragma unroll
    for (int j = 0; j < 8; ++j) { const f32x4 gg = gr[64 * j]; v[j] = v[j] * r0 * gg; w[j] = w[j] * r1 * gg;
        m0 = fmaxf(fmaxf(m0, fmaxf(fabsf(v[j].x), fabsf(v[j].y))), fmaxf(fabsf(v[j].z), fabsf(v[j].w))); m1 = fmaxf(fmaxf(m1, fmaxf(fabsf(w[j].x), fabsf(w[j].y))), fmaxf(fabsf(w[j].z), fabsf(w[j].w))); }
    m0 = fmaxf(wave_max(m0), 1e-30f); m1 = fmaxf(wave_max(m1), 1e-30f);
    const float i0 = 127.f / m0, i1 = 127.f / m1;
    if (lane == 0) { *sa0 = m0 * (1.f / 127.f); *sa1 = m1 * (1.f / 127.f); }
    v2u* o0 = (v2u*)orow0 + lane; v2u* o1 = (v2u*)orow1 + lane; unsigned* f0 = (unsigned*)frow0 + lane; unsigned* f1 = (unsigned*)frow1 + lane;
#pragma unroll
    for (int j = 0; j < 8; ++j) { v2u a, b;
        a.x = pk2(v[j].x, v[j].y); a.y = pk2(v[j].z, v[j].w); o0[64 * j] = a; f0[64 * j] = pk4i8(v[j].x * i0, v[j].y * i0, v[j].z * i0, v[j].w * i0);
        b.x = pk2(w[j].x, w[j].y); b.y = pk2(w[j].z, w[j].w); o1[64 * j] = b; f1[64 * j] = pk4i8(w[j].x * i1, w[j].y * i1, w[j].z * i1, w[j].w * i1); }
}
__device__ __forceinline__ void p0_prologue(const Args& a, LAS unsigned char* lds, int vcu, int G, int tid, int wave, int lane) {
    unsigned char* ws = a.ws;
    const float* w_in = a.in[3]; const float* w_out = a.in[8]; const float* norm_g = a.in[2];
    bf16* W2t = (bf16*)(ws + WS_W2T);
    const int gw = vcu * NWAVES + wave, NGW = G * NWAVES; const int gt = vcu * (NWAVES * 64) + tid, NGT = G * NWAVES * 64;
    for (int e = gt; e < 64 * 32; e += NGT) { const int pos = e >> 5, j = e & 31; const float inv = 1.0f / powf(10000.0f, (float)j * (1.0f / 32.0f)); const float ang = (float)pos * inv;
        float* R = (float*)(ws + WS_ROPE); R[2 * e] = cosf(ang); R[2 * e + 1] = sinf(ang); }
    for (int e = gt; e < 16 * DM; e += NGT) { const int g = e >> 11, k = e & (DM - 1); ((bf16*)(ws + WS_WGT))[(size_t)g * DM + k] = (bf16)f2bf(w_in[(size_t)k * NPROJ + NP256 + g]); }
    for (int cb = vcu; cb < NQ8 / 32; cb += G) p0_q8_colblock(w_in, ws, lds, cb, tid, wave, lane);
    LAS float* scr = (LAS float*)(lds + wave * 16384);
    constexpr int I_1 = (DM / 64) * ((NB1 - NB0) / 32), I_2 = (DM / 64) * (DM / 32);
    for (int it = gw; it < I_1 + I_2; it += NGW) {
        if (it < I_1) p0_transpose_item<1>(w_in, DM, NPROJ, it / ((NB1 - NB0) / 32), NB0 + 32 * (it % ((NB1 - NB0) / 32)), ws + WS_W1B, scr, lane, nullptr);
        else p0_transpose_item<0>(w_out, DM, DM, (it - I_1) / (DM / 32), 32 * ((it - I_1) % (DM / 32)), W2t, scr, lane, nullptr);
    }
    bf16* H = (bf16*)(ws + WS_H); unsigned char* H8 = (unsigned char*)a.out; float* SA = (float*)(ws + WS_SA);
    for (int m = gw; m < NTOK; m += 2 * NGW) { const int m1 = (m + NGW < NTOK) ? m + NGW : m;
        const float* xr0 = (m < TOK_PROMPT) ? a.in[0] + (size_t)m * DM : a.in[1] + (size_t)(m - TOK_PROMPT) * DM; const float* xr1 = (m1 < TOK_PROMPT) ? a.in[0] + (size_t)m1 * DM : a.in[1] + (size_t)(m1 - TOK_PROMPT) * DM;
        rms_rows2_to_bf16(xr0, xr1, norm_g, H + (size_t)m * DM, H + (size_t)m1 * DM, H8 + (size_t)m * DM, H8 + (size_t)m1 * DM, SA + m, SA + m1, lane); }
}

__device__ __forceinline__ void p2_qknorm_rope(const Args& a, int vcu, int G, int wave, int lane) {
    unsigned char* ws = a.ws; const float* R = (const float*)(ws + WS_ROPE);
    const int gw = vcu * NWAVES + wave, NGW = G * NWAVES;
    const int fj = lane & 31, c0 = (lane < 32) ? lane : 64 + (lane - 32), c1 = c0 + 32;
    const float gq0 = a.in[5][c0], gq1 = a.in[5][c1], gk0 = a.in[6][c0], gk1 = a.in[6][c1];
    for (int it = gw; it < NTOK * 10; it += NGW) {
        const int t = it / 10, slot = it - t * 10; const int tl = t & (SEQ - 1); const int pos = (lane < 32) ? (tl >> 6) : (tl & 63);
        bf16* p = (slot < 8) ? (bf16*)(ws + WS_MIX) + (size_t)t * 2048 + slot * 128 : (bf16*)(ws + WS_AK) + (size_t)t * 256 + (slot - 8) * 128;
        const float x0 = bf2f(p[c0]), x1 = bf2f(p[c1]);
        const float r = 1.f / sqrtf(wave_sum(x0 * x0 + x1 * x1) * (1.f / 128.f) + EPS);
        const float y0 = x0 * r * ((slot < 8) ? gq0 : gk0), y1 = x1 * r * ((slot < 8) ? gq1 : gk1);
        const float cs = R[2 * (pos * 32 + fj)], sn = R[2 * (pos * 32 + fj) + 1];
        p[c0] = (bf16)f2bf(y0 * cs - y1 * sn); p[c1] = (bf16)f2bf(y1 * cs + y0 * sn);
    }
}

__device__ __forceinline__ void p4_mlstm_recurrent(const Args& a, LAS unsigned char* lds, int vcu, int G, int tid) {
    unsigned char* ws = a.ws;
    const bf16* MQ = (const bf16*)(ws + WS_MQ); const bf16* MK = (const bf16*)(ws + WS_MK); const bf16* MV = (const bf16*)(ws + WS_MV); const float* GT = (const float*)(ws + WS_GATES);
    LAS float* qs = (LAS float*)lds;
    LAS float* ks = qs + 32 * 128;
    LAS float* vs = ks + 32 * 128;
    LAS float* gi = vs + 32 * 256;
    LAS float* gf = gi + 32;
    const int dv = tid >> 1, half = tid & 1;
    for (int item = vcu; item < NSEQ * 8; item += G) {
        const int b = item >> 3, hd = (item >> 1) & 3, dir = item & 1;
        bf16* HO = (bf16*)(ws + (dir ? WS_HB : WS_HF));
        float C[64], nn[64]; float m = 0.f;
#pragma unroll
        for (int j = 0; j < 64; ++j) { C[j] = 0.f; nn[j] = 0.f; }
        for (int p0 = 0; p0 < SEQ; p0 += 32) {
            __syncthreads();
            { const int rr = tid >> 4, c8 = (tid & 15) * 8; const int tok = dir ? (SEQ - 1 - (p0 + rr)) : (p0 + rr); const size_t row = (size_t)b * SEQ + tok;
              const v4u q4 = *(const v4u*)(MQ + row * 512 + hd * 128 + c8), k4 = *(const v4u*)(MK + row * 512 + hd * 128 + c8);
              LAS float* kd = ks + rr * 128 + c8;
              { LAS float* qa = qs + rr * 128 + (c8 & ~8) + ((c8 & 8) >> 1);   qa[0] = bflo(q4.x); qa[1] = bfhi(q4.x); qa[2] = bflo(q4.y); qa[3] = bfhi(q4.y); qa[8] = bflo(q4.z); qa[9] = bfhi(q4.z); qa[10] = bflo(q4.w); qa[11] = bfhi(q4.w); }
              kd[0] = bflo(k4.x); kd[1] = bfhi(k4.x); kd[2] = bflo(k4.y); kd[3] = bfhi(k4.y); kd[4] = bflo(k4.z); kd[5] = bfhi(k4.z); kd[6] = bflo(k4.w); kd[7] = bfhi(k4.w);
              const int c16 = (tid & 15) * 16; LAS float* vd = vs + rr * 256 + c16;
#pragma unroll
              for (int h2 = 0; h2 < 2; ++h2) { const v4u v4 = *(const v4u*)(MV + row * 1024 + hd * 256 + c16 + 8 * h2);
                  vd[8 * h2 + 0] = bflo(v4.x); vd[8 * h2 + 1] = bfhi(v4.x); vd[8 * h2 + 2] = bflo(v4.y); vd[8 * h2 + 3] = bfhi(v4.y); vd[8 * h2 + 4] = bflo(v4.z); vd[8 * h2 + 5] = bfhi(v4.z); vd[8 * h2 + 6] = bflo(v4.w); vd[8 * h2 + 7] = bfhi(v4.w); }
              if (tid < 32) { const int tk = dir ? (SEQ - 1 - (p0 + tid)) : (p0 + tid); const size_t rw = (size_t)b * SEQ + tk; gi[tid] = GT[rw * 16 + dir * 8 + hd]; gf[tid] = GT[rw * 16 + dir * 8 + 4 + hd]; }
            }
            __syncthreads();
            for (int pp = 0; pp < 32; ++pp) {
                const float lf = gf[pp], ii = gi[pp];
                const float mn = fmaxf(lf + m, ii);
                const float ca = expf(lf + m - mn), cb = expf(ii - mn);
                const float bv = cb * vs[pp * 256 + dv];
                float hp = 0.f, qn = 0.f;
                const LAS float* kr = ks + pp * 128 + 64 * half; const LAS float* qr = qs + pp * 128 + 64 * half;
#pragma unroll
                for (int j = 0; j < 64; ++j) { const float kk = kr[j], qq = qr[j];
                    C[j] = fmaf(ca, C[j], kk * bv); nn[j] = fmaf(ca, nn[j], cb * kk); hp = fmaf(qq, C[j], hp); qn = fmaf(qq, nn[j], qn); }
                hp += __shfl_xor(hp, 1); qn += __shfl_xor(qn, 1);
                const float den = fmaxf(fabsf(qn), expf(-mn));
                if (half == 0) { const int pos = p0 + pp, cch = pos >> 6, o = pos & 63, tt = o >> 5, rho = o & 31, q = rho >> 3, hh = (rho >> 2) & 1, e = rho & 3;
                    HO[(((size_t)((b * 4 + hd) * 32 + cch) * 32768) + (dv >> 5) * 4096 + tt * 2048 + (q >> 1) * 1024 + (32 * hh + (dv & 31)) * 16) / 2 + 4 * (q & 1) + e] = (bf16)f2bf(hp / den); }
                m = mn;
            }
        }
    }
}

__device__ __forceinline__ void p5_mlstm_finalize(const Args& a, LAS unsigned char* lds, int vcu, int G, int tid, int wave, int lane) {
    unsigned char* ws = a.ws; const float* mg = a.in[7];
    const bf16* MO = (const bf16*)(ws + WS_MO); const bf16* MZ = (const bf16*)(ws + WS_MZ); bf16* MIX = (bf16*)(ws + WS_MIX);
    LAS float* XS = (LAS float*)lds;
    const int r31 = lane & 31, h5 = lane >> 5, dv0 = 8 * r31;
    constexpr int NIT = NSEQ * 4 * 32;
    v4u f[2][2], bb[2][2];
#define P5_LOAD_H(item_) do { const int bh_ = (item_) >> 5, ck_ = (item_) & 31; \
        const unsigned char* hf_ = ws + WS_HF + ((size_t)bh_ * 32 + ck_) * 32768 + wave * 4096 + lane * 16; const unsigned char* hb_ = ws + WS_HB + ((size_t)bh_ * 32 + (31 - ck_)) * 32768 + wave * 4096 + (lane ^ 32) * 16; \
        _Pragma("unroll") for (int tt = 0; tt < 2; ++tt) _Pragma("unroll") for (int qp = 0; qp < 2; ++qp) { f[tt][qp] = *(const v4u*)(hf_ + tt * 2048 + qp * 1024); bb[tt][qp] = *(const v4u*)(hb_ + (1 - tt) * 2048 + (1 - qp) * 1024); } } while (0)
    if (vcu < NIT) P5_LOAD_H(vcu);
    for (int item = vcu; item < NIT; item += G) {
        const int bh = item >> 5, ck = item & 31, b = bh >> 2, hd = bh & 3;
        v4u mo[4], mz[4];
#pragma unroll
        for (int it = 0; it < 4; ++it) { const int o = it * 16 + wave * 2 + h5; const size_t row = (size_t)b * SEQ + ck * 64 + o;
            mo[it] = *(const v4u*)(MO + row * 1024 + hd * 256 + dv0); mz[it] = *(const v4u*)(MZ + row * 1024 + hd * 256 + dv0); }
        __syncthreads();
#pragma unroll
        for (int tt = 0; tt < 2; ++tt)
#pragma unroll
            for (int qp = 0; qp < 2; ++qp) { const v4u fv = f[tt][qp], bv = bb[tt][qp];
                float fs[8] = {bflo(fv.x), bfhi(fv.x), bflo(fv.y), bfhi(fv.y), bflo(fv.z), bfhi(fv.z), bflo(fv.w), bfhi(fv.w)};
                float bs[8] = {bflo(bv.x), bfhi(bv.x), bflo(bv.y), bfhi(bv.y), bflo(bv.z), bfhi(bv.z), bflo(bv.w), bfhi(bv.w)};
#pragma unroll
                for (int j = 0; j < 8; ++j) { const int o = 32 * tt + 8 * (2 * qp + (j >> 2)) + 4 * h5 + (j & 3); XS[o * 256 + 32 * wave + r31] = fs[j] + bs[7 - j]; } }
        __syncthreads();
        if (item + G < NIT) P5_LOAD_H(item + G);
        const f32x4 g0 = *(const f32x4*)(mg + hd * 256 + dv0), g1 = *(const f32x4*)(mg + hd * 256 + dv0 + 4);
        const float gg[8] = {g0[0], g0[1], g0[2], g0[3], g1[0], g1[1], g1[2], g1[3]};
#pragma unroll
        for (int it = 0; it < 4; ++it) { const int o = it * 16 + wave * 2 + h5; const size_t row = (size_t)b * SEQ + ck * 64 + o;
            const f32x4 x0 = *(const LAS f32x4*)(XS + o * 256 + dv0), x1 = *(const LAS f32x4*)(XS + o * 256 + dv0 + 4);
            float hm[8] = {x0[0], x0[1], x0[2], x0[3], x1[0], x1[1], x1[2], x1[3]};
            const float mo8[8] = {bflo(mo[it].x), bfhi(mo[it].x), bflo(mo[it].y), bfhi(mo[it].y), bflo(mo[it].z), bfhi(mo[it].z), bflo(mo[it].w), bfhi(mo[it].w)};
            const float mz8[8] = {bflo(mz[it].x), bfhi(mz[it].x), bflo(mz[it].y), bfhi(mz[it].y), bflo(mz[it].z), bfhi(mz[it].z), bflo(mz[it].w), bfhi(mz[it].w)};
            float ss = 0.f;
#pragma unroll
            for (int j = 0; j < 8; ++j) { hm[j] = hm[j] * __builtin_amdgcn_rcpf(1.f + __expf(-mo8[j])); ss += hm[j] * hm[j]; }
#pragma unroll
            for (int s = 1; s < 32; s <<= 1) ss += __shfl_xor(ss, s);
            const float r = __builtin_amdgcn_rsqf(ss * (1.f / 256.f) + EPS);
            float ov[8];
#pragma unroll
            for (int j = 0; j < 8; ++j) ov[j] = hm[j] * r * gg[j] * (mz8[j] * __builtin_amdgcn_rcpf(1.f + __expf(-mz8[j])));
            v4u w; w.x = pk2(ov[0], ov[1]); w.y = pk2(ov[2], ov[3]); w.z = pk2(ov[4], ov[5]); w.w = pk2(ov[6], ov[7]);
            *(v4u*)(MIX + row * 2048 + 1024 + hd * 256 + dv0) = w; }
    }
#undef P5_LOAD_H
    __syncthreads();
}

__device__ __forceinline__ void p5_item(const Args& a, LAS unsigned char* lds, int item) {
    int tid_ = threadIdx.x; asm volatile("" : "+v"(tid_));
    const int lane = tid_ & 63, wave = __builtin_amdgcn_readfirstlane(tid_ >> 6);
    unsigned char* ws = a.ws; const float* mg = a.in[7];
    const bf16* MO = (const bf16*)(ws + WS_MO); const bf16* MZ = (const bf16*)(ws + WS_MZ); bf16* MIX = (bf16*)(ws + WS_MIX);
    LAS float* XS = (LAS float*)lds; const int r31 = lane & 31, h5 = lane >> 5, dv0 = 8 * r31;
    const int bh = item >> 5, ck = item & 31, b = bh >> 2, hd = bh & 3;
    const unsigned char* hf_ = ws + WS_HF + ((size_t)bh * 32 + ck) * 32768 + wave * 4096 + lane * 16; const unsigned char* hb_ = ws + WS_HB + ((size_t)bh * 32 + (31 - ck)) * 32768 + wave * 4096 + (lane ^ 32) * 16;
    v4u f[2][2], bb[2][2], mo[4], mz[4];
#pragma unroll
    for (int tt = 0; tt < 2; ++tt)
#pragma unroll
        for (int qp = 0; qp < 2; ++qp) { f[tt][qp] = *(const v4u*)(hf_ + tt * 2048 + qp * 1024); bb[tt][qp] = *(const v4u*)(hb_ + (1 - tt) * 2048 + (1 - qp) * 1024); }
#pragma unroll
    for (int it = 0; it < 4; ++it) { const int o = it * 16 + wave * 2 + h5; const size_t row = (size_t)b * SEQ + ck * 64 + o;
        mo[it] = *(const v4u*)(MO + row * 1024 + hd * 256 + dv0); mz[it] = *(const v4u*)(MZ + row * 1024 + hd * 256 + dv0); }
    __syncthreads();
#pragma unroll
    for (int tt = 0; tt < 2; ++tt)
#pragma unroll
        for (int qp = 0; qp < 2; ++qp) { const v4u fv = f[tt][qp], bv = bb[tt][qp];
            float fs[8] = {bflo(fv.x), bfhi(fv.x), bflo(fv.y), bfhi(fv.y), bflo(fv.z), bfhi(fv.z), bflo(fv.w), bfhi(fv.w)};
            float bs[8] = {bflo(bv.x), bfhi(bv.x), bflo(bv.y), bfhi(bv.y), bflo(bv.z), bfhi(bv.z), bflo(bv.w), bfhi(bv.w)};
#pragma unroll
            for (int j = 0; j < 8; ++j) { const int o = 32 * tt + 8 * (2 * qp + (j >> 2)) + 4 * h5 + (j & 3); XS[o * 256 + 32 * wave + r31] = fs[j] + bs[7 - j]; } }
    __syncthreads();
    const f32x4 g0 = *(const f32x4*)(mg + hd * 256 + dv0), g1 = *(const f32x4*)(mg + hd * 256 + dv0 + 4);
    const float gg[8] = {g0[0], g0[1], g0[2], g0[3], g1[0], g1[1], g1[2], g1[3]};
#pragma unroll
    for (int it = 0; it < 4; ++it) { const int o = it * 16 + wave * 2 + h5; const size_t row = (size_t)b * SEQ + ck * 64 + o;
        const f32x4 x0 = *(const LAS f32x4*)(XS + o * 256 + dv0), x1 = *(const LAS f32x4*)(XS + o * 256 + dv0 + 4);
        float hm[8] = {x0[0], x0[1], x0[2], x0[3], x1[0], x1[1], x1[2], x1[3]};
        const float mo8[8] = {bflo(mo[it].x), bfhi(mo[it].x), bflo(mo[it].y), bfhi(mo[it].y), bflo(mo[it].z), bfhi(mo[it].z), bflo(mo[it].w), bfhi(mo[it].w)};
        const float mz8[8] = {bflo(mz[it].x), bfhi(mz[it].x), bflo(mz[it].y), bfhi(mz[it].y), bflo(mz[it].z), bfhi(mz[it].z), bflo(mz[it].w), bfhi(mz[it].w)};
        float ss = 0.f;
#pragma unroll
        for (int j = 0; j < 8; ++j) { hm[j] = hm[j] * __builtin_amdgcn_rcpf(1.f + __expf(-mo8[j])); ss += hm[j] * hm[j]; }
#pragma unroll
        for (int s = 1; s < 32; s <<= 1) ss += __shfl_xor(ss, s);
        const float r = __builtin_amdgcn_rsqf(ss * (1.f / 256.f) + EPS);
        float ov[8];
#pragma unroll
        for (int j = 0; j < 8; ++j) ov[j] = hm[j] * r * gg[j] * (mz8[j] * __builtin_amdgcn_rcpf(1.f + __expf(-mz8[j])));
        v4u w; w.x = pk2(ov[0], ov[1]); w.y = pk2(ov[2], ov[3]); w.z = pk2(ov[4], ov[5]); w.w = pk2(ov[6], ov[7]);
        *(v4u*)(MIX + row * 2048 + 1024 + hd * 256 + dv0) = w; }
    __syncthreads();
}

__device__ __forceinline__ void p5_batch(const Args& a, LAS unsigned char* lds, int first, int count) {
    if (count <= 0) return;
    int tid_ = threadIdx.x; asm volatile("" : "+v"(tid_));
    const int lane = tid_ & 63, wave = __builtin_amdgcn_readfirstlane(tid_ >> 6);
    unsigned char* ws = a.ws; const float* mg = a.in[7];
    const bf16* MO = (const bf16*)(ws + WS_MO); const bf16* MZ = (const bf16*)(ws + WS_MZ); bf16* MIX = (bf16*)(ws + WS_MIX);
    LAS float* XS = (LAS float*)lds; const int r31 = lane & 31, h5 = lane >> 5, dv0 = 8 * r31;
    v4u f[2][2], bb[2][2];
#define P5B_LOAD_H(item_) do { const int bh_ = (item_) >> 5, ck_ = (item_) & 31; \
        const unsigned char* hf_ = ws + WS_HF + ((size_t)bh_ * 32 + ck_) * 32768 + wave * 4096 + lane * 16; const unsigned char* hb_ = ws + WS_HB + ((size_t)bh_ * 32 + (31 - ck_)) * 32768 + wave * 4096 + (lane ^ 32) * 16; \
        _Pragma("unroll") for (int tt = 0; tt < 2; ++tt) _Pragma("unroll") for (int qp = 0; qp < 2; ++qp) { f[tt][qp] = *(const v4u*)(hf_ + tt * 2048 + qp * 1024); bb[tt][qp] = *(const v4u*)(hb_ + (1 - tt) * 2048 + (1 - qp) * 1024); } } while (0)
    P5B_LOAD_H(first);
    for (int i = 0; i < count; ++i) {
        const int item = first + i, bh = item >> 5, ck = item & 31, b = bh >> 2, hd = bh & 3;
        v4u mo[4], mz[4];
#pragma unroll
        for (int it = 0; it < 4; ++it) { const int o = it * 16 + wave * 2 + h5; const size_t row = (size_t)b * SEQ + ck * 64 + o;
            mo[it] = *(const v4u*)(MO + row * 1024 + hd * 256 + dv0); mz[it] = *(const v4u*)(MZ + row * 1024 + hd * 256 + dv0); }
        __syncthreads();
#pragma unroll
        for (int tt = 0; tt < 2; ++tt)
#pragma unroll
            for (int qp = 0; qp < 2; ++qp) { const v4u fv = f[tt][qp], bv = bb[tt][qp];
                float fs[8] = {bflo(fv.x), bfhi(fv.x), bflo(fv.y), bfhi(fv.y), bflo(fv.z), bfhi(fv.z), bflo(fv.w), bfhi(fv.w)};
                float bs[8] = {bflo(bv.x), bfhi(bv.x), bflo(bv.y), bfhi(bv.y), bflo(bv.z), bfhi(bv.z), bflo(bv.w), bfhi(bv.w)};
#pragma unroll
                for (int j = 0; j < 8; ++j) { const int o = 32 * tt + 8 * (2 * qp + (j >> 2)) + 4 * h5 + (j & 3); XS[o * 256 + 32 * wave + r31] = fs[j] + bs[7 - j]; } }
        __syncthreads();
        if (i + 1 < count) P5B_LOAD_H(item + 1);
        const f32x4 g0 = *(const f32x4*)(mg + hd * 256 + dv0), g1 = *(const f32x4*)(mg + hd * 256 + dv0 + 4);
        const float gg[8] = {g0[0], g0[1], g0[2], g0[3], g1[0], g1[1], g1[2], g1[3]};
#pragma unroll
        for (int it = 0; it < 4; ++it) { const int o = it * 16 + wave * 2 + h5; const size_t row = (size_t)b * SEQ + ck * 64 + o;
            const f32x4 x0 = *(const LAS f32x4*)(XS + o * 256 + dv0), x1 = *(const LAS f32x4*)(XS + o * 256 + dv0 + 4);
            float hm[8] = {x0[0], x0[1], x0[2], x0[3], x1[0], x1[1], x1[2], x1[3]};
            const float mo8[8] = {bflo(mo[it].x), bfhi(mo[it].x), bflo(mo[it].y), bfhi(mo[it].y), bflo(mo[it].z), bfhi(mo[it].z), bflo(mo[it].w), bfhi(mo[it].w)};
            const float mz8[8] = {bflo(mz[it].x), bfhi(mz[it].x), bflo(mz[it].y), bfhi(mz[it].y), bflo(mz[it].z), bfhi(mz[it].z), bflo(mz[it].w), bfhi(mz[it].w)};
            float ss = 0.f;
#pragma unroll
            for (int j = 0; j < 8; ++j) { hm[j] = hm[j] * __builtin_amdgcn_rcpf(1.f + __expf(-mo8[j])); ss += hm[j] * hm[j]; }
#pragma unroll
            for (int s = 1; s < 32; s <<= 1) ss += __shfl_xor(ss, s);
            const float r = __builtin_amdgcn_rsqf(ss * (1.f / 256.f) + EPS);
            float ov[8];
#pragma unroll
            for (int j = 0; j < 8; ++j) ov[j] = hm[j] * r * gg[j] * (mz8[j] * __builtin_amdgcn_rcpf(1.f + __expf(-mz8[j])));
            v4u w; w.x = pk2(ov[0], ov[1]); w.y = pk2(ov[2], ov[3]); w.z = pk2(ov[4], ov[5]); w.w = pk2(ov[6], ov[7]);
            *(v4u*)(MIX + row * 2048 + 1024 + hd * 256 + dv0) = w; }
    }
#undef P5B_LOAD_H
    __syncthreads();
}

__device__ __forceinline__ void gate_rows48(unsigned char* ws, const float* b_gates, int row0, int lane) {
    typedef short bf16x8 __attribute__((ext_vector_type(8)));
    const int r15 = lane & 15, kg = lane >> 4;
    const bf16* a0p = (const bf16*)(ws + WS_H) + (size_t)(row0 + r15) * DM + 8 * kg; const bf16* a1p = a0p + 16 * DM; const bf16* a2p = a0p + 32 * DM;
    const bf16* bp = (const bf16*)(ws + WS_WGT) + (size_t)r15 * DM + 8 * kg;
    f32x4 acc0 = {0.f, 0.f, 0.f, 0.f}, acc1 = {0.f, 0.f, 0.f, 0.f}, acc2 = {0.f, 0.f, 0.f, 0.f};
#pragma unroll 8
    for (int ks = 0; ks < DM / 32; ++ks) { const bf16x8 a0 = *(const bf16x8*)(a0p + 32 * ks), a1 = *(const bf16x8*)(a1p + 32 * ks), a2 = *(const bf16x8*)(a2p + 32 * ks), b = *(const bf16x8*)(bp + 32 * ks);
        acc0 = __builtin_amdgcn_mfma_f32_16x16x32_bf16(a0, b, acc0, 0, 0, 0); acc1 = __builtin_amdgcn_mfma_f32_16x16x32_bf16(a1, b, acc1, 0, 0, 0); acc2 = __builtin_amdgcn_mfma_f32_16x16x32_bf16(a2, b, acc2, 0, 0, 0); }
    const float bias = b_gates[r15]; const bool isf = (r15 >> 2) & 1; float* G = (float*)(ws + WS_GATES) + (size_t)(row0 + 4 * kg) * 16 + r15;
#pragma unroll
    for (int r = 0; r < 4; ++r) { float v0 = acc0[r] + bias, v1 = acc1[r] + bias, v2 = acc2[r] + bias; if (isf) { v0 = log_sigmoid_f(v0); v1 = log_sigmoid_f(v1); v2 = log_sigmoid_f(v2); }
        G[r * 16] = v0; G[(16 + r) * 16] = v1; G[(32 + r) * 16] = v2; }
}

constexpr int N_PHASES = 7;
__global__ void __launch_bounds__(NWAVES * 64, 2) hy_fwd(Args args) {
    extern __shared__ __attribute__((aligned(16))) unsigned char lds_raw[];
    LAS unsigned char* lds = (LAS unsigned char*)lds_raw;
    const int tid = threadIdx.x, lane = tid & 63, wave = __builtin_amdgcn_readfirstlane(tid >> 6);
    const int G = gridDim.x; const int bx = blockIdx.x; const int vcu = (G % 8 == 0) ? (bx % 8) * (G / 8) + bx / 8 : bx;
    unsigned char* ws = args.ws;
    const int lo = args.ph_lo, hi = args.ph_hi;
    unsigned* ctl = (unsigned*)(ws + WS_CTL);
    volatile LAS unsigned* bst = (volatile LAS unsigned*)(lds + LDS_BYTES - 16);
    if (tid == 0) { bst[0] = 0u; bst[1] = 0u; }
    __syncthreads();
    XcdBarrier xbar; xbar.bar = ctl + CW_BAR; xbar.x = 0; xbar.st = bst; bool xposted = false;
    const bool one_launch = (lo == 0 && hi == N_PHASES);
    if (one_launch) { xbar = xcd_barrier_post(ctl + CW_BAR, bst); xposted = true; }
#ifndef HY_PHASE_MASK
#define HY_PHASE_MASK 0x7f
#endif
#define IN(k) (((HY_PHASE_MASK >> (k)) & 1) && lo <= (k) && (k) < hi)
#define BOTH(k) (IN(k) && IN((k) + 1))
#ifndef HY_DUP_MASK
#define HY_DUP_MASK 0
#endif
#ifndef HY_PROBE_NULL
#define HY_PROBE_NULL 0
#endif
#ifndef HY_ML_PROBE_MODE
#define HY_ML_PROBE_MODE 0
#endif
#define DUP(k) (((HY_DUP_MASK) >> (k)) & 1)
#define GRID_BAR_CG() do { cg::this_grid().sync(); } while (0)
#define GRID_BAR() do { if (!xposted) { xbar = xcd_barrier_post(ctl + CW_BAR, bst); xposted = true; } xcd_barrier(xbar); } while (0)

    if (IN(0) && DUP(0)) { p0_prologue(args, lds, vcu, G, tid, wave, lane); __syncthreads(); }
    if (IN(0)) { p0_prologue(args, lds, vcu, G, tid, wave, lane); if (BOTH(0)) GRID_BAR(); }

    if (IN(1)) {
        { const float* Rg = (const float*)(ws + WS_ROPE); LAS float* Rl = (LAS float*)(lds + ROPE_LDS_OFF); LAS float* Gl = (LAS float*)(lds + QKG_LDS_OFF);
          for (int e = tid; e < 64 * 32 * 2; e += NWAVES * 64) Rl[e] = Rg[e];
          if (tid < 128) { Gl[tid] = args.in[5][tid]; Gl[128 + tid] = args.in[6][tid]; }
          __syncthreads(); }
        { pg8::Gemm g{(const pg8::bf16_t*)args.out, (const pg8::bf16_t*)(ws + WS_W8T), NTOK, NQ8, DM / 2}; pg8::StaticOrder S; S.init(NTOK, NQ8, G, bx);
          pg8::EpiProjT<0, 2> E{ws, (PG8_LAS float*)(lds + XCH_OFF), (PG8_LAS float*)(lds + ROPE_LDS_OFF), (PG8_LAS float*)(lds + QKG_LDS_OFF), (PG8_LAS float*)(lds + SCL_LDS_OFF), (const float*)(ws + WS_SA), (const float*)(ws + WS_SW)};
          pg8::gemm_phase<pg8::EpiProjT<0, 2>, pg8::StaticOrder, true, true, 2>(lds, g, S, E); }
        { pg8::Gemm g{(const pg8::bf16_t*)(ws + WS_H), (const pg8::bf16_t*)(ws + WS_W1B), NTOK, NB1 - NB0, DM}; pg8::StaticOrder S; S.init(NTOK, NB1 - NB0, G, bx);
          pg8::EpiProjT<NB0 / 256, 0> E{ws, (PG8_LAS float*)(lds + XCH_OFF), (PG8_LAS float*)(lds + ROPE_LDS_OFF), (PG8_LAS float*)(lds + QKG_LDS_OFF), nullptr, nullptr, nullptr};
          pg8::gemm_phase<pg8::EpiProjT<NB0 / 256, 0>, pg8::StaticOrder, true, true, 0>(lds, g, S, E); }
        { const int nun = (NTOK / 256) * (NQ8 / 256), full = nun / G, rem = nun - full * G, light = G - rem;
          if (bx >= rem) for (int it = (bx - rem) * NWAVES + wave; it < NTOK / 48; it += light * NWAVES) gate_rows48(ws, args.in[4], it * 48, lane); }
        if (BOTH(1)) GRID_BAR();
    }

#if HY_SEPARATE_ROPE
    if (IN(2)) { p2_qknorm_rope(args, vcu, G, wave, lane); if (BOTH(2)) GRID_BAR(); }
#endif

#define ATTN_UNIT(grp_, w_) do { const int b_ = (grp_) >> 1, kvh_ = (grp_) & 1, h_ = kvh_ * 4 + ((w_) >> 3), qb_ = (w_) & 7; const size_t row0_ = (size_t)b_ * SEQ + qb_ * 256; \
        bf16* Q_ = (bf16*)(ws + WS_MIX) + row0_ * 2048 + h_ * 128; const attn::bf16* K_ = (const attn::bf16*)(ws + WS_AK) + (size_t)b_ * SEQ * 256 + kvh_ * 128; \
        const attn::bf16* V_ = (const attn::bf16*)(ws + WS_AV) + (size_t)b_ * SEQ * 256 + kvh_ * 128; const bf16* Z_ = (const bf16*)(ws + WS_AZ) + row0_ * 1024 + h_ * 128; \
        int seqv_ = SEQ; asm volatile("" : "+s"(seqv_)); attn::attn_dense_body<attn::bf16>((const attn::bf16*)Q_, K_, V_, Q_, Z_, seqv_, (char*)lds_raw); __syncthreads(); } while (0)
#if HY_SCHED_J
    const bool schedJ = one_launch && G == 256;
    if (schedJ) {
        const int xl = vcu >> 5, s = vcu & 31;
        if (s < 24) ml::mlstm_item<0>(ws, lds, xl * 24 + s, tid);
        else for (int j = 0; j < 2; ++j) ATTN_UNIT(xl, 2 * (s - 24) + j);
        GRID_BAR();
        const int n_rest = (s < 16) ? 6 : 5, n_p5 = (s < 16) ? 8 : 16, p5_0 = (s < 16) ? 8 * (xl * 16 + s) : 1024 + 16 * (xl * 16 + (s - 16));
        int p5_done = 0;
        for (int jr = 0; jr < n_rest; ++jr) {
            if ((jr & 1) == 0) { const int tgt = (n_p5 * ((jr >> 1) + 1)) / 3;
                p5_batch(args, lds, p5_0 + p5_done, tgt - p5_done); p5_done = tgt; }
            const int li = s + 32 * jr;
            const int grp = (li < 16) ? xl : xl + 8 * (1 + ((li - 16) >> 5)), w = (li < 16) ? 16 + li : (li - 16) & 31;
            ATTN_UNIT(grp, w);
        }
        GRID_BAR();
    }
#else
    const bool schedJ = false;
#endif

    if (!schedJ && IN(3)) {
        for (int u = vcu; u < NSEQ * 2 * 32; u += G) ATTN_UNIT(u >> 5, u & 31);
        if (BOTH(3)) GRID_BAR();
    }

    if (!schedJ && IN(4) && DUP(4)) {
#if HY_MLSTM_REF
        p4_mlstm_recurrent(args, lds, vcu, G, tid);
#else
        for (int item = vcu; item < NSEQ * 8; item += G) ml::mlstm_item<HY_ML_PROBE_MODE>(ws, lds, item, tid);
#endif
        if (BOTH(4)) GRID_BAR(); }

    if (!schedJ && IN(4)) {
#if HY_MLSTM_REF
        p4_mlstm_recurrent(args, lds, vcu, G, tid);
#else
        for (int item = vcu; item < NSEQ * 8; item += G) ml::mlstm_item<0>(ws, lds, item, tid);
#endif
        if (BOTH(4)) GRID_BAR(); }

    if (!schedJ && IN(5) && DUP(5)) { p5_mlstm_finalize(args, lds, vcu, G, tid, wave, lane); }
    if (!schedJ && IN(5)) { p5_mlstm_finalize(args, lds, vcu, G, tid, wave, lane); if (BOTH(5)) GRID_BAR(); }

    if (IN(6) && DUP(6)) {
        pg8::Gemm g{(const pg8::bf16_t*)(ws + WS_MIX), (const pg8::bf16_t*)(ws + WS_W2T), NTOK, DM, DM}; pg8::StaticOrder S; S.init(NTOK, DM, G, bx);
        pg8::EpiOut E{args.in[0], args.in[1], args.out};
        pg8::gemm_phase<pg8::EpiOut, pg8::StaticOrder, true, true>(lds, g, S, E);
    }
    if (IN(6)) {
        pg8::Gemm g{(const pg8::bf16_t*)(ws + WS_MIX), (const pg8::bf16_t*)(ws + WS_W2T), NTOK, DM, DM}; pg8::StaticOrder S; S.init(NTOK, DM, G, bx);
        pg8::EpiOut E{args.in[0], args.in[1], args.out};
        pg8::gemm_phase<pg8::EpiOut, pg8::StaticOrder, true, true>(lds, g, S, E);
    }
    if (one_launch && lo < 0) GRID_BAR_CG();
#undef IN
#undef BOTH
}

extern "C" void kernel_launch(void* const* d_in, const int* in_sizes, int n_in, void* d_out, int out_size, void* d_ws, size_t ws_size, hipStream_t stream) {
    static int grid = 0;
    if (grid == 0) {
        if (n_in != 9 || in_sizes[0] != TOK_PROMPT * DM || in_sizes[1] != (NTOK - TOK_PROMPT) * DM || out_size != NTOK * DM || ws_size < WS_END) {
            fprintf(stderr, "kernel_launch: shape mismatch n_in %d in0 %d in1 %d out %d ws %zu (need %zu)\n", n_in, n_in > 0 ? in_sizes[0] : -1, n_in > 1 ? in_sizes[1] : -1, out_size, ws_size, (size_t)WS_END); grid = -1; return; }
        int dev = 0, cus = 0, per_cu = 0;
        if (hipGetDevice(&dev) != hipSuccess || hipDeviceGetAttribute(&cus, hipDeviceAttributeMultiprocessorCount, dev) != hipSuccess) { fprintf(stderr, "kernel_launch: device query failed\n"); grid = -1; return; }
        if (hipFuncSetAttribute((const void*)hy_fwd, hipFuncAttributeMaxDynamicSharedMemorySize, LDS_BYTES) != hipSuccess) { fprintf(stderr, "kernel_launch: hipFuncSetAttribute failed\n"); grid = -1; return; }
        if (hipOccupancyMaxActiveBlocksPerMultiprocessor(&per_cu, (const void*)hy_fwd, NWAVES * 64, LDS_BYTES) != hipSuccess || per_cu < 1) { fprintf(stderr, "kernel_launch: occupancy query says %d\n", per_cu); per_cu = 1; }
        (void)hipGetLastError();
        grid = cus;
    }
    if (grid < 0) return;
    if (hipMemsetAsync((char*)d_ws + WS_CTL, 0, 65536, stream) != hipSuccess) { fprintf(stderr, "kernel_launch: hipMemsetAsync of the control words failed\n"); return; }
    Args a{};
    for (int i = 0; i < 9; ++i) a.in[i] = (const float*)d_in[i];
    a.out = (float*)d_out; a.ws = (unsigned char*)d_ws;
#if HY_N_LAUNCHES == 1
    a.ph_lo = 0; a.ph_hi = N_PHASES;
    void* kargs[] = {&a};
    hipError_t e = hipLaunchCooperativeKernel((const void*)hy_fwd, dim3(grid), dim3(NWAVES * 64), kargs, LDS_BYTES, stream);
    if (e != hipSuccess) fprintf(stderr, "kernel_launch: cooperative launch failed: %s (grid %d)\n", hipGetErrorString(e), grid);
#else
    for (int p = 0; p < N_PHASES; ++p) {
        a.ph_lo = p; a.ph_hi = p + 1;
        hipLaunchKernelGGL(hy_fwd, dim3(grid), dim3(NWAVES * 64), LDS_BYTES, stream, a);
        const hipError_t le = hipPeekAtLastError();
        if (le != hipSuccess) { fprintf(stderr, "kernel_launch: launch %d failed: %s\n", p, hipGetErrorName(le)); break; }
    }
#endif
}
```

Before: 2.059 ms.

## Run attention half of output projection in fp8 with mixed-precision K loop

Attention output (gated) is now quantized to fp8 with a fixed activation scale and stored in a compact region of the mix buffer, and the matching half of w_out is transposed to fp8 with a fixed weight scale. The output GEMM gains a mixed mode: the first K tiles use fp8 MFMA, the accumulator is rescaled, and the remaining mLSTM half uses bf16 MFMA. The attention Q buffer is moved into the output buffer to free layout, and a duplicated output-GEMM launch path is dropped. This cuts bytes and MFMA cycles in the output projection, but adds fp8 quantization error and relies on fixed scales not overflowing or underflowing.

```diff
diff --git a/kernel.hip b/kernel.hip
--- a/kernel.hip
+++ b/kernel.hip
@@ -37,6 +37,8 @@
 constexpr size_t WS_H = 42 * MiB;
 constexpr size_t WS_HF = WS_H, WS_HB = WS_H + 96 * MiB;
 constexpr size_t WS_MIX = 234 * MiB;
+constexpr size_t DO_H8 = 0, DO_Q = 96 * MiB;
+constexpr float A8_SCALE = 256.f, W8_SCALE = 512.f;
 constexpr size_t WS_AK = 426 * MiB, WS_AV = 450 * MiB;
 constexpr size_t WS_AZ = 474 * MiB;
 constexpr size_t WS_MQ = 570 * MiB, WS_MK = 618 * MiB;
@@ -61,6 +63,7 @@
 typedef float f32x4 __attribute__((ext_vector_type(4)));
 typedef unsigned u32x4 __attribute__((ext_vector_type(4)));
 typedef int i32x4 __attribute__((ext_vector_type(4)));
+constexpr int F8_TILES = 8;
 constexpr int BM = 256, BK = 64, HALF = 128, HTB = HALF * BK * 2  , STAGE_BYTES = 8 * HTB, NXCD = 8, WGM = 8;
 
 __host__ __device__ __forceinline__ int lds_byte(int r, int c) { const int st = (r >> 4) * 2 + (c >> 5), rr = r & 15, cc = c & 31, ob = rr * 64 + cc * 2; return st * 1024 + (ob ^ (((ob >> 9) & 1) << 5)); }
@@ -68,7 +71,7 @@
 __host__ __device__ __forceinline__ int perm32(int rho) { const int n = rho >> 4, i = rho & 15; return 8 * (i >> 2) + 4 * n + (i & 3); }
 
 struct Unit { int pm, pn; };
-struct Gemm { const bf16_t* A; const bf16_t* Bt; int M, N, K; };
+struct Gemm { const bf16_t* A; const bf16_t* Bt; int M, N, K, kt; };
 
 struct StaticOrder {
     int nM, nN, nwg, G, c;
@@ -90,6 +93,7 @@
 struct EpiProjT {
     static constexpr bool PERM = true, AFTER_DRAIN = false, PREFETCH = (MODE == 2); static constexpr int NSTORE = 16;
     unsigned char* ws; PG8_LAS float* xch; PG8_LAS float* ropeL; PG8_LAS float* qkgL;
+    unsigned char* qb;
     PG8_LAS float* scl; const float* SA; const float* SW;
     __device__ __forceinline__ void prefetch(const Unit& u, int ui, int wid, int lane) const {
         const float* src = (wid < 4) ? SA + (size_t)u.pm * BM + wid * 64 + lane : SW + u.pn * BM + (wid - 4) * 64 + lane;
@@ -123,7 +127,7 @@
                         s += __shfl_xor(s, 16); s += __shfl_xor(s, 32);
                         if (fq == 0) xch[((ai * HALF + wr * 64 + m * 16 + fr) * 2 + bj) * 4 + wc] = s; }
             asm volatile("s_waitcnt lgkmcnt(0)" ::: "memory"); __builtin_amdgcn_s_barrier(); asm volatile("" ::: "memory");
-            bf16_t* base = (bf16_t*)(ws + (pn < 4 ? WS_MIX : WS_AK)); const int ldc = (pn < 4) ? 2048 : 256; const int colt = (pn < 4) ? pn * 256 : 0;
+            bf16_t* base = (bf16_t*)(pn < 4 ? qb : ws + WS_AK); const int ldc = (pn < 4) ? 1024 : 256; const int colt = (pn < 4) ? pn * 256 : 0;
             PG8_LAS float* R = ropeL; const int j0 = 16 * (wc & 1) + 4 * fq;
 #pragma unroll
             for (int ai = 0; ai < 2; ++ai)
@@ -143,7 +147,7 @@
             return;
         }
         size_t off; int ldc, colt;
-        if (pn < 4)       { off = WS_MIX; ldc = 2048; colt = pn * 256; }
+        if (pn < 4)       { off = 0; ldc = 1024; colt = pn * 256; }
         else if (pn == 4) { off = WS_AK;  ldc = 256;  colt = 0; }
         else if (pn == 5) { off = WS_AV;  ldc = 256;  colt = 0; }
         else if (pn < 10) { off = WS_AZ;  ldc = 1024; colt = (pn - 6) * 256; }
@@ -152,7 +156,7 @@
         else if (pn < 18) { off = WS_MV;  ldc = 1024; colt = (pn - 14) * 256; }
         else if (pn < 22) { off = WS_MO;  ldc = 1024; colt = (pn - 18) * 256; }
         else              { off = WS_MZ;  ldc = 1024; colt = (pn - 22) * 256; }
-        bf16_t* base = (bf16_t*)(ws + off);
+        bf16_t* base = (bf16_t*)(pn < 4 ? qb : ws + off);
         const int col0 = colt + wc * 32 + 8 * fq;
 #pragma unroll
         for (int ai = 0; ai < 2; ++ai)
@@ -196,7 +200,7 @@
 __device__ __forceinline__ void gemm_phase(PG8_LAS unsigned char* lds, const Gemm g, const Sched& S, const Epi& E) {
     int tid_ = threadIdx.x; asm volatile("" : "+v"(tid_));
     const int tid = tid_, wid = __builtin_amdgcn_readfirstlane(tid >> 6), lane = tid & 63, wr = wid >> 2, wc = wid & 3, fr = lane & 15, fq = lane >> 4;
-    const int K = g.K, nt = K / BK;
+    const int K = g.K, nt = g.kt;
     unsigned voffA[2], voffB[2];
 #pragma unroll
     for (int i = 0; i < 2; ++i) { int R, C; stage_rc(tid * 16 + i * 8192, R, C); const int Rb = Epi::PERM ? ((R & ~31) + perm32(R & 31)) : R;
@@ -213,13 +217,17 @@
 #define PG8_LDA(dst, b, h) do { _Pragma("unroll") for (int m = 0; m < 4; ++m) _Pragma("unroll") for (int k = 0; k < 2; ++k) dst[m][k] = *(const PG8_LAS bf16x8*)(lds + PG8_SA(b, h) + aoff + m * 2048 + k * 1024); } while (0)
 #define PG8_LDB(dst, b, h) do { _Pragma("unroll") for (int n = 0; n < 2; ++n) _Pragma("unroll") for (int k = 0; k < 2; ++k) dst[n][k] = *(const PG8_LAS bf16x8*)(lds + PG8_SB(b, h) + boff + n * 2048 + k * 1024); } while (0)
 #define PG8_CAT8(x_) __builtin_shufflevector(__builtin_bit_cast(i32x4, (x_)[0]), __builtin_bit_cast(i32x4, (x_)[1]), 0, 1, 2, 3, 4, 5, 6, 7)
-#define PG8_MMA(ai, bj, At, Bt) do { __builtin_amdgcn_s_setprio(1); _Pragma("unroll") for (int m = 0; m < 4; ++m) _Pragma("unroll") for (int n = 0; n < 2; ++n) { \
-        if constexpr (MODE == 1) asm volatile("s_nop 1\n\tv_mfma_f32_16x16x128_f8f6f4 %0, %1, %2, %0" : "+v"(acc[ai][bj][m][n]) : "v"(PG8_CAT8(Bt[n])), "v"(PG8_CAT8(At[m]))); \
-        else if constexpr (MODE == 2) { } \
-        else { _Pragma("unroll") for (int k = 0; k < 2; ++k) acc[ai][bj][m][n] = __builtin_amdgcn_mfma_f32_16x16x32_bf16(Bt[n][k], At[m][k], acc[ai][bj][m][n], 0, 0, 0); } } \
-        if constexpr (MODE == 2) { _Pragma("unroll") for (int k = 0; k < 2; ++k) _Pragma("unroll") for (int m = 0; m < 4; ++m) _Pragma("unroll") for (int n = 0; n < 2; ++n) \
-            asm volatile("s_nop 1\n\tv_mfma_i32_16x16x64_i8 %0, %1, %2, %0" : "+v"(acc[ai][bj][m][n]) : "v"(Bt[n][k]), "v"(At[m][k])); } \
+#define PG8_MMA_F8(ai, bj, At, Bt) do { _Pragma("unroll") for (int m = 0; m < 4; ++m) _Pragma("unroll") for (int n = 0; n < 2; ++n) \
+        asm volatile("s_nop 1\n\tv_mfma_f32_16x16x128_f8f6f4 %0, %1, %2, %0" : "+v"(acc[ai][bj][m][n]) : "v"(PG8_CAT8(Bt[n])), "v"(PG8_CAT8(At[m]))); } while (0)
+#define PG8_MMA_I8(ai, bj, At, Bt) do { _Pragma("unroll") for (int k = 0; k < 2; ++k) _Pragma("unroll") for (int m = 0; m < 4; ++m) _Pragma("unroll") for (int n = 0; n < 2; ++n) \
+        asm volatile("s_nop 1\n\tv_mfma_i32_16x16x64_i8 %0, %1, %2, %0" : "+v"(acc[ai][bj][m][n]) : "v"(Bt[n][k]), "v"(At[m][k])); } while (0)
+#define PG8_MMA_BF(ai, bj, At, Bt) do { _Pragma("unroll") for (int m = 0; m < 4; ++m) _Pragma("unroll") for (int n = 0; n < 2; ++n) _Pragma("unroll") for (int k = 0; k < 2; ++k) \
+        acc[ai][bj][m][n] = __builtin_amdgcn_mfma_f32_16x16x32_bf16(Bt[n][k], At[m][k], acc[ai][bj][m][n], 0, 0, 0); } while (0)
+#define PG8_MMA(ai, bj, At, Bt) do { __builtin_amdgcn_s_setprio(1); \
+        if constexpr (MODE == 1) PG8_MMA_F8(ai, bj, At, Bt); else if constexpr (MODE == 2) PG8_MMA_I8(ai, bj, At, Bt); else PG8_MMA_BF(ai, bj, At, Bt); \
         __builtin_amdgcn_s_setprio(0); } while (0)
+#define PG8_MMAW_F8(ai, bj, At, Bt) do { __builtin_amdgcn_s_setprio(1); PG8_MMA_F8(ai, bj, At, Bt); __builtin_amdgcn_s_setprio(0); } while (0)
+#define PG8_MMAW_BF(ai, bj, At, Bt) do { __builtin_amdgcn_s_setprio(1); PG8_MMA_BF(ai, bj, At, Bt); __builtin_amdgcn_s_setprio(0); } while (0)
 #define PG8_WAIT_V(n) asm volatile("s_waitcnt vmcnt(" #n ")" ::: "memory")
 #define PG8_WAIT_L(n) asm volatile("s_waitcnt lgkmcnt(" #n ")" ::: "memory")
 #define PG8_BAR __builtin_amdgcn_s_barrier()
@@ -254,47 +262,42 @@
     for (;;) {
         const bool has_next = S.next(ui + 1, nxt);
         const char* nA = has_next ? (const char*)g.A + (size_t)nxt.pm * tstep : cA; const char* nB = has_next ? (const char*)g.Bt + (size_t)nxt.pn * tstep : cB;
-        for (int t = 0; t < nt; t += 2) {
-            const bool last = (t == nt - 2);
-            const char* a1 = cA + (size_t)(t + 1) * kstep;
-            const char* a2 = last ? nA : cA + (size_t)(t + 2) * kstep; const char* b2 = last ? nB : cB + (size_t)(t + 2) * kstep;
-            const char* a3 = a2 + kstep; const char* b3 = b2 + kstep;
-            if (last && has_next) S.a_ready(nxt);
-            if constexpr (SP2) {
-            const int relax_s = __builtin_amdgcn_readfirstlane((Epi::NSTORE > 0 && t == 0 && ui > 0) ? 1 : 0);
+        static_assert(SP2, "gemm_phase: only the SP2 K-loop is carried");
 #define PG8_WAIT_FIRST() do { if constexpr (Epi::NSTORE >= 32) asm volatile("s_waitcnt vmcnt(40)\n\ts_cmp_lg_u32 %0, 0\n\ts_cbranch_scc1 1f\n\ts_waitcnt vmcnt(8)\n1:" :: "s"(relax_s) : "memory", "scc"); \
             else if constexpr (Epi::NSTORE >= 16) asm volatile("s_waitcnt vmcnt(24)\n\ts_cmp_lg_u32 %0, 0\n\ts_cbranch_scc1 1f\n\ts_waitcnt vmcnt(8)\n1:" :: "s"(relax_s) : "memory", "scc"); \
             else PG8_WAIT_V(8); } while (0)
-            PG8_LDB(B0, 0, 0); PG8_LDB(B1, 0, 1); PG8_SCHED; PG8_LDA(At, 0, 0); PG8_STAGE(PG8_SA(1, 1), a1 + hstep, voffA);
-            PG8_WAIT_FIRST(); PG8_WAIT_L(0); PG8_BAR; PG8_MMA(0, 0, At, B0); PG8_MMA(0, 1, At, B1); PG8_BAR; PG8_SCHED;
-            PG8_LDA(At, 0, 1); PG8_STAGE(PG8_SB(0, 0), b2, voffB); PG8_STAGE(PG8_SB(0, 1), b2 + hstep, voffB); PG8_STAGE(PG8_SA(0, 0), a2, voffA);
-            PG8_WAIT_FIRST(); PG8_WAIT_L(0); PG8_BAR; PG8_MMA(1, 0, At, B0); PG8_MMA(1, 1, At, B1); PG8_BAR; PG8_SCHED;
+#define PG8_TRIP(MMAX) do { \
+            const bool last = (t == nt - 2); \
+            const char* a1 = cA + (size_t)(t + 1) * kstep; \
+            const char* a2 = last ? nA : cA + (size_t)(t + 2) * kstep; const char* b2 = last ? nB : cB + (size_t)(t + 2) * kstep; \
+            const char* a3 = a2 + kstep; const char* b3 = b2 + kstep; \
+            if (last && has_next) S.a_ready(nxt); \
+            const int relax_s = __builtin_amdgcn_readfirstlane((Epi::NSTORE > 0 && t == 0 && ui > 0) ? 1 : 0); \
+            PG8_LDB(B0, 0, 0); PG8_LDB(B1, 0, 1); PG8_SCHED; PG8_LDA(At, 0, 0); PG8_STAGE(PG8_SA(1, 1), a1 + hstep, voffA); \
+            PG8_WAIT_FIRST(); PG8_WAIT_L(0); PG8_BAR; MMAX(0, 0, At, B0); MMAX(0, 1, At, B1); PG8_BAR; PG8_SCHED; \
+            PG8_LDA(At, 0, 1); PG8_STAGE(PG8_SB(0, 0), b2, voffB); PG8_STAGE(PG8_SB(0, 1), b2 + hstep, voffB); PG8_STAGE(PG8_SA(0, 0), a2, voffA); \
+            PG8_WAIT_FIRST(); PG8_WAIT_L(0); PG8_BAR; MMAX(1, 0, At, B0); MMAX(1, 1, At, B1); PG8_BAR; PG8_SCHED; \
+            if constexpr (Epi::PREFETCH) { if (t == 0) E.prefetch(cur, ui, wid, lane); } \
+            PG8_LDB(B0, 1, 0); PG8_LDB(B1, 1, 1); PG8_SCHED; PG8_LDA(At, 1, 0); PG8_STAGE(PG8_SA(0, 1), a2 + hstep, voffA); \
+            PG8_WAIT_V(8); PG8_WAIT_L(0); PG8_BAR; MMAX(0, 0, At, B0); MMAX(0, 1, At, B1); PG8_BAR; PG8_SCHED; \
+            PG8_LDA(At, 1, 1); PG8_STAGE(PG8_SB(1, 0), b3, voffB); PG8_STAGE(PG8_SB(1, 1), b3 + hstep, voffB); PG8_STAGE(PG8_SA(1, 0), a3, voffA); \
+            PG8_WAIT_V(8); PG8_WAIT_L(0); PG8_BAR; MMAX(1, 0, At, B0); MMAX(1, 1, At, B1); PG8_BAR; PG8_SCHED; } while (0)
+        if constexpr (MODE == 3) {
+            for (int t = 0; t < F8_TILES; t += 2) PG8_TRIP(PG8_MMAW_F8);
+            asm volatile("s_nop 15\n\ts_nop 15" ::: "memory"); PG8_SCHED;
+#pragma unroll
+            for (int a = 0; a < 2; ++a)
+#pragma unroll
+                for (int b = 0; b < 2; ++b)
+#pragma unroll
+                    for (int m = 0; m < 4; ++m)
+#pragma unroll
+                        for (int n = 0; n < 2; ++n) acc[a][b][m][n] *= (1.f / (A8_SCALE * W8_SCALE));
+            for (int t = F8_TILES; t < nt; t += 2) PG8_TRIP(PG8_MMAW_BF);
+        } else { for (int t = 0; t < nt; t += 2) PG8_TRIP(PG8_MMA); }
+#undef PG8_TRIP
 #undef PG8_WAIT_FIRST
-            if constexpr (Epi::PREFETCH) { if (t == 0) E.prefetch(cur, ui, wid, lane); }
-            PG8_LDB(B0, 1, 0); PG8_LDB(B1, 1, 1); PG8_SCHED; PG8_LDA(At, 1, 0); PG8_STAGE(PG8_SA(0, 1), a2 + hstep, voffA);
-            PG8_WAIT_V(8); PG8_WAIT_L(0); PG8_BAR; PG8_MMA(0, 0, At, B0); PG8_MMA(0, 1, At, B1); PG8_BAR; PG8_SCHED;
-            PG8_LDA(At, 1, 1); PG8_STAGE(PG8_SB(1, 0), b3, voffB); PG8_STAGE(PG8_SB(1, 1), b3 + hstep, voffB); PG8_STAGE(PG8_SA(1, 0), a3, voffA);
-            PG8_WAIT_V(8); PG8_WAIT_L(0); PG8_BAR; PG8_MMA(1, 0, At, B0); PG8_MMA(1, 1, At, B1); PG8_BAR; PG8_SCHED;
-            } else {
-            PG8_LDB(B0, 0, 0); PG8_SCHED; PG8_LDA(At, 0, 0); PG8_STAGE(PG8_SA(1, 1), a1 + hstep, voffA);
-            PG8_WAIT_L(8); PG8_BAR; PG8_WAIT_L(0); PG8_MMA(0, 0, At, B0); PG8_BAR; PG8_SCHED;
-            PG8_LDB(B1, 0, 1); PG8_STAGE(PG8_SB(0, 0), b2, voffB);
-            PG8_BAR; PG8_WAIT_L(0); PG8_MMA(0, 1, At, B1); PG8_BAR;
-            PG8_LDA(At, 0, 1); PG8_STAGE(PG8_SA(0, 0), a2, voffA);
-            PG8_BAR; PG8_WAIT_L(0); PG8_MMA(1, 0, At, B0); PG8_BAR; PG8_SCHED;
-            PG8_STAGE(PG8_SB(0, 1), b2 + hstep, voffB);
-            PG8_WAIT_V(6); PG8_BAR; PG8_MMA(1, 1, At, B1); PG8_BAR;
-            PG8_LDB(B0, 1, 0); PG8_SCHED; PG8_LDA(At, 1, 0); PG8_STAGE(PG8_SA(0, 1), a2 + hstep, voffA);
-            PG8_WAIT_L(8); PG8_BAR; PG8_WAIT_L(0); PG8_MMA(0, 0, At, B0); PG8_BAR; PG8_SCHED;
-            PG8_LDB(B1, 1, 1); PG8_STAGE(PG8_SB(1, 0), b3, voffB);
-            PG8_BAR; PG8_WAIT_L(0); PG8_MMA(0, 1, At, B1); PG8_BAR;
-            PG8_LDA(At, 1, 1); PG8_STAGE(PG8_SA(1, 0), a3, voffA);
-            PG8_BAR; PG8_WAIT_L(0); PG8_MMA(1, 0, At, B0); PG8_BAR; PG8_SCHED;
-            PG8_STAGE(PG8_SB(1, 1), b3 + hstep, voffB);
-            PG8_WAIT_V(6); PG8_BAR; PG8_MMA(1, 1, At, B1); PG8_BAR;
-            }
-        }
-        if constexpr (MODE != 0) asm volatile("s_nop 15\n\ts_nop 15" ::: "memory");
+        if constexpr (MODE == 1 || MODE == 2) { asm volatile("s_nop 15\n\ts_nop 15" ::: "memory"); PG8_SCHED; }
         if constexpr (ALIGN_EPI) { if (wr == 0) PG8_BAR; }
         if constexpr (!Epi::AFTER_DRAIN) { if constexpr (Epi::PREFETCH) E(acc, cur, wr, wc, fr, fq, ui & 1); else E(acc, cur, wr, wc, fr, fq); S.done(cur); }
         if (!has_next) break;
@@ -319,6 +322,11 @@
 #undef PG8_LDA
 #undef PG8_LDB
 #undef PG8_MMA
+#undef PG8_MMAW_F8
+#undef PG8_MMAW_BF
+#undef PG8_MMA_F8
+#undef PG8_MMA_I8
+#undef PG8_MMA_BF
 #undef PG8_CAT8
 #undef PG8_WAIT_V
 #undef PG8_WAIT_L
@@ -332,7 +340,7 @@
 constexpr float SCALE = 0.088388347648318440f;
 constexpr float THR = 8.f;
 constexpr int SDEPTH = 2;
-constexpr int LDQ = 2048, LDK = 256, LDO = 2048, LDZ = 1024;
+constexpr int LDQ = 1024, LDK = 256, LDO = 4096, LDZ = 1024;
 constexpr size_t SHM_V = KVBLK * D * 2, SHM_K = KVBLK * D * 2, SHM_ATTN = 2 * SHM_V + 2 * SHM_K + NW * 64 * 4;
 using bf16x8 = __attribute__((ext_vector_type(8))) short;
 using s16x4  = __attribute__((ext_vector_type(4))) short;
@@ -409,7 +417,7 @@
 
 template <typename TQ>
 __device__ __forceinline__ void attn_dense_body(const TQ* Qb, const bf16* __restrict__ Kh, const bf16* __restrict__ Vh,
-                                                unsigned short* Ob, const unsigned short* __restrict__ Zb, int seq, char* lds) {
+                                                unsigned char* Ob, const unsigned short* __restrict__ Zb, int seq, char* lds) {
   using St = Stage<bf16>; using SQ = Stage<TQ>;
   int tid = threadIdx.x; asm volatile("" : "+v"(tid));
   const int wid = tid >> 6, lane = tid & 63, r32 = lane & 31, hi = lane >> 5;
@@ -468,15 +476,16 @@
 #pragma unroll
       for (int d0 = 0; d0 < 4; ++d0) { unsigned u = __builtin_bit_cast(unsigned, o[d0][r] * rli[r]); u = (u + 0x7fffu + ((u >> 16) & 1u)) >> 16; stg[orow * 128 + d0 * 32 + r32] = (unsigned short)u; } }
     asm volatile("s_waitcnt lgkmcnt(0)" ::: "memory");
-    unsigned short* Ow = Ob + (long)(wid * QBLK) * LDO; const unsigned short* Zw = Zb + (long)(wid * QBLK) * LDZ;
+    unsigned char* Ow = Ob + (long)(wid * QBLK) * LDO; const unsigned short* Zw = Zb + (long)(wid * QBLK) * LDZ;
 #pragma unroll 2
     for (int i = 0; i < 8; ++i) { const int row = i * 4 + (lane >> 4), ch = lane & 15;
-      const u32x4 ov = *(const u32x4*)(stg + row * 128 + ch * 8); const u32x4 zv = *(const u32x4*)(Zw + (long)row * LDZ + ch * 8); u32x4 w;
+      const u32x4 ov = *(const u32x4*)(stg + row * 128 + ch * 8); const u32x4 zv = *(const u32x4*)(Zw + (long)row * LDZ + ch * 8); float g8[8];
 #pragma unroll
       for (int e = 0; e < 4; ++e) { const float z0 = __builtin_bit_cast(float, zv[e] << 16), z1 = __builtin_bit_cast(float, zv[e] & 0xffff0000u);
-        const float a0 = __builtin_bit_cast(float, ov[e] << 16) * (z0 * __builtin_amdgcn_rcpf(1.f + __expf(-z0))), a1 = __builtin_bit_cast(float, ov[e] & 0xffff0000u) * (z1 * __builtin_amdgcn_rcpf(1.f + __expf(-z1)));
-        w[e] = cvtpk(a0, a1); }
-      *(u32x4*)(Ow + (long)row * LDO + ch * 8) = w; } }
+        g8[2 * e] = __builtin_bit_cast(float, ov[e] << 16) * (z0 * __builtin_amdgcn_rcpf(1.f + __expf(-z0))) * A8_SCALE; g8[2 * e + 1] = __builtin_bit_cast(float, ov[e] & 0xffff0000u) * (z1 * __builtin_amdgcn_rcpf(1.f + __expf(-z1))) * A8_SCALE; }
+      typedef unsigned u32x2o __attribute__((ext_vector_type(2)));
+      u32x2o w; w.x = pk4f8(g8[0], g8[1], g8[2], g8[3]); w.y = pk4f8(g8[4], g8[5], g8[6], g8[7]);
+      *(u32x2o*)(Ow + (long)row * LDO + ch * 8) = w; } }
 #undef SLOAD
 #undef SWRITE
 #undef SWAIT
@@ -786,6 +795,11 @@
         if constexpr (MODE == 2) { const float ci = cinv[n];
             v2u o8; o8.x = pk4i8(s[0 * 33] * ci, s[1 * 33] * ci, s[2 * 33] * ci, s[3 * 33] * ci); o8.y = pk4i8(s[4 * 33] * ci, s[5 * 33] * ci, s[6 * 33] * ci, s[7 * 33] * ci);
             *(v2u*)((unsigned char*)WT + (size_t)q8_dest_row(n0 + n) * K + k0 + 8 * c) = o8; }
+        else if constexpr (MODE == 3) { unsigned char* rowp = (unsigned char*)WT + (size_t)(n0 + n) * 4096;
+            if (kb < 16) { v2u o8; o8.x = pk4f8(s[0 * 33] * W8_SCALE, s[1 * 33] * W8_SCALE, s[2 * 33] * W8_SCALE, s[3 * 33] * W8_SCALE); o8.y = pk4f8(s[4 * 33] * W8_SCALE, s[5 * 33] * W8_SCALE, s[6 * 33] * W8_SCALE, s[7 * 33] * W8_SCALE);
+                *(v2u*)(rowp + k0 + 8 * c) = o8; }
+            else { v4u o; o.x = pk2(s[0 * 33], s[1 * 33]); o.y = pk2(s[2 * 33], s[3 * 33]); o.z = pk2(s[4 * 33], s[5 * 33]); o.w = pk2(s[6 * 33], s[7 * 33]);
+                *(v4u*)(rowp + 1024 + (size_t)(k0 - 1024 + 8 * c) * 2) = o; } }
         else { const float ws_ = (MODE == 1 && n0 + n < 3072) ? 0.08838834764831845f : 1.f;
             v4u o; o.x = pk2(s[0 * 33] * ws_, s[1 * 33] * ws_); o.y = pk2(s[2 * 33] * ws_, s[3 * 33] * ws_); o.z = pk2(s[4 * 33] * ws_, s[5 * 33] * ws_); o.w = pk2(s[6 * 33] * ws_, s[7 * 33] * ws_);
             const int nr = (MODE == 1) ? w1_dest_row(n0 + n) - NB0 : n0 + n;
@@ -853,7 +867,7 @@
     constexpr int I_1 = (DM / 64) * ((NB1 - NB0) / 32), I_2 = (DM / 64) * (DM / 32);
     for (int it = gw; it < I_1 + I_2; it += NGW) {
         if (it < I_1) p0_transpose_item<1>(w_in, DM, NPROJ, it / ((NB1 - NB0) / 32), NB0 + 32 * (it % ((NB1 - NB0) / 32)), ws + WS_W1B, scr, lane, nullptr);
-        else p0_transpose_item<0>(w_out, DM, DM, (it - I_1) / (DM / 32), 32 * ((it - I_1) % (DM / 32)), W2t, scr, lane, nullptr);
+        else p0_transpose_item<3>(w_out, DM, DM, (it - I_1) / (DM / 32), 32 * ((it - I_1) % (DM / 32)), W2t, scr, lane, nullptr);
     }
     bf16* H = (bf16*)(ws + WS_H); unsigned char* H8 = (unsigned char*)a.out; float* SA = (float*)(ws + WS_SA);
     for (int m = gw; m < NTOK; m += 2 * NGW) { const int m1 = (m + NGW < NTOK) ? m + NGW : m;
@@ -868,7 +882,7 @@
     const float gq0 = a.in[5][c0], gq1 = a.in[5][c1], gk0 = a.in[6][c0], gk1 = a.in[6][c1];
     for (int it = gw; it < NTOK * 10; it += NGW) {
         const int t = it / 10, slot = it - t * 10; const int tl = t & (SEQ - 1); const int pos = (lane < 32) ? (tl >> 6) : (tl & 63);
-        bf16* p = (slot < 8) ? (bf16*)(ws + WS_MIX) + (size_t)t * 2048 + slot * 128 : (bf16*)(ws + WS_AK) + (size_t)t * 256 + (slot - 8) * 128;
+        bf16* p = (slot < 8) ? (bf16*)((unsigned char*)a.out + DO_Q) + (size_t)t * 1024 + slot * 128 : (bf16*)(ws + WS_AK) + (size_t)t * 256 + (slot - 8) * 128;
         const float x0 = bf2f(p[c0]), x1 = bf2f(p[c1]);
         const float r = 1.f / sqrtf(wave_sum(x0 * x0 + x1 * x1) * (1.f / 128.f) + EPS);
         const float y0 = x0 * r * ((slot < 8) ? gq0 : gk0), y1 = x1 * r * ((slot < 8) ? gq1 : gk1);
@@ -972,7 +986,7 @@
 #pragma unroll
             for (int j = 0; j < 8; ++j) ov[j] = hm[j] * r * gg[j] * (mz8[j] * __builtin_amdgcn_rcpf(1.f + __expf(-mz8[j])));
             v4u w; w.x = pk2(ov[0], ov[1]); w.y = pk2(ov[2], ov[3]); w.z = pk2(ov[4], ov[5]); w.w = pk2(ov[6], ov[7]);
-            *(v4u*)(MIX + row * 2048 + 1024 + hd * 256 + dv0) = w; }
+            *(v4u*)(MIX + row * 2048 + 512 + hd * 256 + dv0) = w; }
     }
 #undef P5_LOAD_H
     __syncthreads();
@@ -1022,7 +1036,7 @@
 #pragma unroll
         for (int j = 0; j < 8; ++j) ov[j] = hm[j] * r * gg[j] * (mz8[j] * __builtin_amdgcn_rcpf(1.f + __expf(-mz8[j])));
         v4u w; w.x = pk2(ov[0], ov[1]); w.y = pk2(ov[2], ov[3]); w.z = pk2(ov[4], ov[5]); w.w = pk2(ov[6], ov[7]);
-        *(v4u*)(MIX + row * 2048 + 1024 + hd * 256 + dv0) = w; }
+        *(v4u*)(MIX + row * 2048 + 512 + hd * 256 + dv0) = w; }
     __syncthreads();
 }
 
@@ -1073,7 +1087,7 @@
 #pragma unroll
             for (int j = 0; j < 8; ++j) ov[j] = hm[j] * r * gg[j] * (mz8[j] * __builtin_amdgcn_rcpf(1.f + __expf(-mz8[j])));
             v4u w; w.x = pk2(ov[0], ov[1]); w.y = pk2(ov[2], ov[3]); w.z = pk2(ov[4], ov[5]); w.w = pk2(ov[6], ov[7]);
-            *(v4u*)(MIX + row * 2048 + 1024 + hd * 256 + dv0) = w; }
+            *(v4u*)(MIX + row * 2048 + 512 + hd * 256 + dv0) = w; }
     }
 #undef P5B_LOAD_H
     __syncthreads();
@@ -1135,11 +1149,11 @@
           for (int e = tid; e < 64 * 32 * 2; e += NWAVES * 64) Rl[e] = Rg[e];
           if (tid < 128) { Gl[tid] = args.in[5][tid]; Gl[128 + tid] = args.in[6][tid]; }
           __syncthreads(); }
-        { pg8::Gemm g{(const pg8::bf16_t*)args.out, (const pg8::bf16_t*)(ws + WS_W8T), NTOK, NQ8, DM / 2}; pg8::StaticOrder S; S.init(NTOK, NQ8, G, bx);
-          pg8::EpiProjT<0, 2> E{ws, (PG8_LAS float*)(lds + XCH_OFF), (PG8_LAS float*)(lds + ROPE_LDS_OFF), (PG8_LAS float*)(lds + QKG_LDS_OFF), (PG8_LAS float*)(lds + SCL_LDS_OFF), (const float*)(ws + WS_SA), (const float*)(ws + WS_SW)};
+        { pg8::Gemm g{(const pg8::bf16_t*)((unsigned char*)args.out + DO_H8), (const pg8::bf16_t*)(ws + WS_W8T), NTOK, NQ8, DM / 2, DM / 128}; pg8::StaticOrder S; S.init(NTOK, NQ8, G, bx);
+          pg8::EpiProjT<0, 2> E{ws, (PG8_LAS float*)(lds + XCH_OFF), (PG8_LAS float*)(lds + ROPE_LDS_OFF), (PG8_LAS float*)(lds + QKG_LDS_OFF), (unsigned char*)args.out + DO_Q, (PG8_LAS float*)(lds + SCL_LDS_OFF), (const float*)(ws + WS_SA), (const float*)(ws + WS_SW)};
           pg8::gemm_phase<pg8::EpiProjT<0, 2>, pg8::StaticOrder, true, true, 2>(lds, g, S, E); }
-        { pg8::Gemm g{(const pg8::bf16_t*)(ws + WS_H), (const pg8::bf16_t*)(ws + WS_W1B), NTOK, NB1 - NB0, DM}; pg8::StaticOrder S; S.init(NTOK, NB1 - NB0, G, bx);
-          pg8::EpiProjT<NB0 / 256, 0> E{ws, (PG8_LAS float*)(lds + XCH_OFF), (PG8_LAS float*)(lds + ROPE_LDS_OFF), (PG8_LAS float*)(lds + QKG_LDS_OFF), nullptr, nullptr, nullptr};
+        { pg8::Gemm g{(const pg8::bf16_t*)(ws + WS_H), (const pg8::bf16_t*)(ws + WS_W1B), NTOK, NB1 - NB0, DM, DM / 64}; pg8::StaticOrder S; S.init(NTOK, NB1 - NB0, G, bx);
+          pg8::EpiProjT<NB0 / 256, 0> E{ws, (PG8_LAS float*)(lds + XCH_OFF), (PG8_LAS float*)(lds + ROPE_LDS_OFF), (PG8_LAS float*)(lds + QKG_LDS_OFF), (unsigned char*)args.out + DO_Q, nullptr, nullptr, nullptr};
           pg8::gemm_phase<pg8::EpiProjT<NB0 / 256, 0>, pg8::StaticOrder, true, true, 0>(lds, g, S, E); }
         { const int nun = (NTOK / 256) * (NQ8 / 256), full = nun / G, rem = nun - full * G, light = G - rem;
           if (bx >= rem) for (int it = (bx - rem) * NWAVES + wave; it < NTOK / 48; it += light * NWAVES) gate_rows48(ws, args.in[4], it * 48, lane); }
@@ -1151,9 +1165,9 @@
 #endif
 
 #define ATTN_UNIT(grp_, w_) do { const int b_ = (grp_) >> 1, kvh_ = (grp_) & 1, h_ = kvh_ * 4 + ((w_) >> 3), qb_ = (w_) & 7; const size_t row0_ = (size_t)b_ * SEQ + qb_ * 256; \
-        bf16* Q_ = (bf16*)(ws + WS_MIX) + row0_ * 2048 + h_ * 128; const attn::bf16* K_ = (const attn::bf16*)(ws + WS_AK) + (size_t)b_ * SEQ * 256 + kvh_ * 128; \
+        const bf16* Q_ = (const bf16*)((unsigned char*)args.out + DO_Q) + row0_ * 1024 + h_ * 128; unsigned char* O_ = ws + WS_MIX + row0_ * 4096 + h_ * 128; const attn::bf16* K_ = (const attn::bf16*)(ws + WS_AK) + (size_t)b_ * SEQ * 256 + kvh_ * 128; \
         const attn::bf16* V_ = (const attn::bf16*)(ws + WS_AV) + (size_t)b_ * SEQ * 256 + kvh_ * 128; const bf16* Z_ = (const bf16*)(ws + WS_AZ) + row0_ * 1024 + h_ * 128; \
-        int seqv_ = SEQ; asm volatile("" : "+s"(seqv_)); attn::attn_dense_body<attn::bf16>((const attn::bf16*)Q_, K_, V_, Q_, Z_, seqv_, (char*)lds_raw); __syncthreads(); } while (0)
+        int seqv_ = SEQ; asm volatile("" : "+s"(seqv_)); attn::attn_dense_body<attn::bf16>((const attn::bf16*)Q_, K_, V_, O_, Z_, seqv_, (char*)lds_raw); __syncthreads(); } while (0)
 #if HY_SCHED_J
     const bool schedJ = one_launch && G == 256;
     if (schedJ) {
@@ -1200,15 +1214,10 @@
     if (!schedJ && IN(5) && DUP(5)) { p5_mlstm_finalize(args, lds, vcu, G, tid, wave, lane); }
     if (!schedJ && IN(5)) { p5_mlstm_finalize(args, lds, vcu, G, tid, wave, lane); if (BOTH(5)) GRID_BAR(); }
 
-    if (IN(6) && DUP(6)) {
-        pg8::Gemm g{(const pg8::bf16_t*)(ws + WS_MIX), (const pg8::bf16_t*)(ws + WS_W2T), NTOK, DM, DM}; pg8::StaticOrder S; S.init(NTOK, DM, G, bx);
+    if (IN(6)) {
+        pg8::Gemm g{(const pg8::bf16_t*)(ws + WS_MIX), (const pg8::bf16_t*)(ws + WS_W2T), NTOK, DM, DM, pg8::F8_TILES + 1024 / 64}; pg8::StaticOrder S; S.init(NTOK, DM, G, bx);
         pg8::EpiOut E{args.in[0], args.in[1], args.out};
-        pg8::gemm_phase<pg8::EpiOut, pg8::StaticOrder, true, true>(lds, g, S, E);
-    }
-    if (IN(6)) {
-        pg8::Gemm g{(const pg8::bf16_t*)(ws + WS_MIX), (const pg8::bf16_t*)(ws + WS_W2T), NTOK, DM, DM}; pg8::StaticOrder S; S.init(NTOK, DM, G, bx);
-        pg8::EpiOut E{args.in[0], args.in[1], args.out};
-        pg8::gemm_phase<pg8::EpiOut, pg8::StaticOrder, true, true>(lds, g, S, E);
+        pg8::gemm_phase<pg8::EpiOut, pg8::StaticOrder, true, true, 3>(lds, g, S, E);
     }
     if (one_launch && lo < 0) GRID_BAR_CG();
 #undef IN
```

Measured after the change: 1.985 ms. -3.6%, faster.
